# Optimization experiments

Measured on AMD Instinct MI355X. Metric: run time of the kernel, lower is better.

Reference implementation:

```python
"""One inference step of a 2-layer hybrid decoder trunk, applied to a prompt group and a sample
group that share every weight array.

Per layer (sandwich RMSNorm around both sub-layers):
  h = RMSNorm(x); z = h @ w_in (single combined projection, columns partitioned among
  RG-LRU input, HGRN2 q/f/i/g, dilated-attention q/k/v of 12 heads, and 3 branch gates)
  branch A: causal depthwise conv (width 4) -> RG-LRU (8 block-diagonal gate blocks)
  branch B: HGRN2 gated linear recurrence, 4 heads with 128x128 matrix state, chunkwise scan
  branch C: dilated causal sliding-window attention, groups (128,1),(512,4),(2048,16),
            4 heads per group, strided key gather, groups merged by softmax denominators
  mixed = sum_k sigmoid(gate_k) * (branch_k @ w_br_k); x += RMSNorm(mixed @ w_out)
  x += RMSNorm(relu(RMSNorm(x) @ w_mlp_up)^2 @ w_mlp_down)

Inputs
  x_prompt      (BATCH, SEQ, D_MODEL)            positions 0..SEQ-1
  x_sample      (DEC_BATCH, DEC_SEQ, D_MODEL)    positions PAST_LEN..PAST_LEN+DEC_SEQ-1
  state_conv    (DEPTH, DEC_BATCH, CONV_W-1, LRU_WIDTH)     last 3 pre-conv RG-LRU inputs
  state_lru     (DEPTH, DEC_BATCH, LRU_WIDTH)               RG-LRU hidden vector
  state_hgrn    (DEPTH, DEC_BATCH, HG_HEADS, HG_DK, HG_DV)  HGRN2 matrix state
  cache_win128  (DEPTH, DEC_BATCH, min(128, PAST_LEN), 2, DIL_HPG, DIL_DH)   k/v rows, group (128,1)
  cache_win512  (DEPTH, DEC_BATCH, min(512, PAST_LEN), 2, DIL_HPG, DIL_DH)   k/v rows, group (512,4)
  cache_win2048 (DEPTH, DEC_BATCH, min(2048, PAST_LEN), 2, DIL_HPG, DIL_DH)  k/v rows, group (2048,16)
  weights stacked over DEPTH.
Output tuple
  y_prompt (BATCH, SEQ, D_MODEL), y_sample (DEC_BATCH, DEC_SEQ, D_MODEL),
  conv_p (DEPTH, BATCH, 3, LRU_WIDTH), conv_s (DEPTH, DEC_BATCH, 3, LRU_WIDTH),
  lru_p (DEPTH, BATCH, LRU_WIDTH), lru_s (DEPTH, DEC_BATCH, LRU_WIDTH),
  hgrn_p (DEPTH, BATCH, 4, 128, 128), hgrn_s (DEPTH, DEC_BATCH, 4, 128, 128),
  win128_p (DEPTH, BATCH, min(128, SEQ), 2, 4, 64), win128_s (DEPTH, DEC_BATCH, min(128, PAST_LEN), 2, 4, 64),
  win512_p, win512_s, win2048_p, win2048_s (same pattern with 512 / 2048).
"""
import jax, jax.numpy as jnp
from jax import lax

D_MODEL = 1024
BATCH = 1
SEQ = 16384
DEPTH = 2
DEC_BATCH = 32
DEC_SEQ = 8
PAST_LEN = 16384

LRU_WIDTH = D_MODEL // 2
LRU_BLOCKS = 8
LRU_BD = LRU_WIDTH // LRU_BLOCKS
CONV_W = 4
LRU_C = 8.0
HG_HEADS = 4
HG_DK = 128
HG_DV = 128
HG_WIDTH = HG_HEADS * HG_DK
HG_CHUNK = 64
DIL_GROUPS = ((128, 1), (512, 4), (2048, 16))
N_GROUPS = 3
DIL_HPG = 4
DIL_DH = 64
DIL_HEADS = N_GROUPS * DIL_HPG
DIL_WIDTH = DIL_HEADS * DIL_DH
DIL_OUT = DIL_HPG * DIL_DH
DIL_QB = 128
N_BRANCH = 3
D_FF = 4 * D_MODEL
EPS = 1e-6
NEG = -1e30
SPLIT_SIZES = (LRU_WIDTH,) + (HG_WIDTH,) * 4 + (DIL_WIDTH,) * 3 + (N_BRANCH * D_MODEL,)
N_IN = sum(SPLIT_SIZES)
F32 = jnp.float32


def _rmsnorm(x, g):
    xf = x.astype(F32)
    y = xf * lax.rsqrt(jnp.mean(xf * xf, axis=-1, keepdims=True) + EPS)
    return (y * g.astype(F32)).astype(x.dtype)


def _masked_softmax(s, valid):
    s = jnp.where(valid, s, NEG)
    m = jnp.max(s, axis=-1, keepdims=True)
    p = jnp.where(valid, jnp.exp(s - m), 0.0)
    l = jnp.sum(p, axis=-1, keepdims=True)
    return p / l, (m + jnp.log(l))[..., 0]


def _lin_comb(left, right):
    a1, b1 = left
    a2, b2 = right
    return a1 * a2, a2 * b1 + b2


def _rglru(u, conv_st, h0, pos0, conv_w, conv_b, wr, br, wi, bi, lam):
    bsz, t_len, width = u.shape
    ext = jnp.concatenate([conv_st.astype(u.dtype), u], axis=1)
    xc = conv_b + sum(ext[:, j:j + t_len] * conv_w[j] for j in range(CONV_W))
    conv_new = ext[:, t_len:]
    xf = xc.astype(F32)
    xb = xf.reshape(bsz, t_len, LRU_BLOCKS, LRU_BD)
    r = jax.nn.sigmoid(jnp.einsum('btnd,nde->btne', xb, wr.astype(F32)).reshape(bsz, t_len, width) + br.astype(F32))
    i = jax.nn.sigmoid(jnp.einsum('btnd,nde->btne', xb, wi.astype(F32)).reshape(bsz, t_len, width) + bi.astype(F32))
    log_a = -LRU_C * r * jax.nn.softplus(-lam.astype(F32))
    pos = pos0 + jnp.arange(t_len)
    mult = jnp.where((pos == 0)[None, :, None], 1.0, jnp.sqrt(-jnp.expm1(2.0 * log_a)))
    a_cum, b_cum = lax.associative_scan(_lin_comb, (jnp.exp(log_a), mult * i * xf), axis=1)
    hs = b_cum + a_cum * h0.astype(F32)[:, None]
    return hs.astype(u.dtype), conv_new, hs[:, -1].astype(h0.dtype)


def _chunk_gated_scan(q, k, v, log_f, s0):
    bsz, t_len, nh, dk = q.shape
    dv = v.shape[-1]
    c = min(HG_CHUNK, t_len)
    n = -(-t_len // c)
    pad = n * c - t_len

    def to_chunks(z):
        z = jnp.pad(z, ((0, 0), (0, pad), (0, 0), (0, 0)))
        return z.reshape(bsz, n, c, nh, z.shape[-1]).swapaxes(0, 1)

    causal = jnp.tril(jnp.ones((c, c), dtype=bool))[None, :, :, None, None]

    def step(state, blk):
        qc, kc, vc, gc = blk
        b = jnp.cumsum(gc, axis=1)
        diff = b[:, :, None] - b[:, None, :]
        decay = jnp.where(causal, jnp.exp(jnp.where(causal, diff, 0.0)), 0.0)
        attn = jnp.einsum('bthd,btshd,bshd->bhts', qc, decay, kc)
        o = jnp.einsum('bhts,bshv->bthv', attn, vc) + jnp.einsum('bthd,bhdv->bthv', qc * jnp.exp(b), state)
        b_last = b[:, -1]
        state = jnp.exp(b_last)[..., None] * state + jnp.einsum('bshd,bshv->bhdv', kc * jnp.exp(b_last[:, None] - b), vc)
        return state, o

    s_fin, o = lax.scan(step, s0, (to_chunks(q), to_chunks(k), to_chunks(v), to_chunks(log_f)))
    o = o.swapaxes(0, 1).reshape(bsz, n * c, nh, dv)[:, :t_len]
    return o, s_fin


def _hgrn2(q_raw, f_raw, i_raw, g_raw, s0, lb, norm_g):
    bsz, t_len, _ = q_raw.shape
    shp = (bsz, t_len, HG_HEADS, HG_DK)
    q = jax.nn.silu(q_raw.astype(F32)).reshape(shp)
    zf = f_raw.astype(F32)
    lbf = lb.astype(F32)
    log_f = jnp.log(lbf + (1.0 - lbf) * jax.nn.sigmoid(zf)).reshape(shp)
    k = ((1.0 - lbf) * jax.nn.sigmoid(-zf)).reshape(shp)
    v = i_raw.astype(F32).reshape(bsz, t_len, HG_HEADS, HG_DV)
    o, s_fin = _chunk_gated_scan(q, k, v, log_f, s0.astype(F32))
    o = o * lax.rsqrt(jnp.mean(o * o, axis=-1, keepdims=True) + EPS) * norm_g.astype(F32)
    o = o.reshape(bsz, t_len, HG_WIDTH) * jax.nn.silu(g_raw.astype(F32))
    return o.astype(q_raw.dtype), s_fin.astype(s0.dtype)


def _dilated_prompt(q, k, v, window, dil):
    bsz, s_len, nh, dh = q.shape
    reach = window // dil
    span = dil * DIL_QB
    s_pad = -(-s_len // span) * span
    m_len = s_pad // dil
    nb = m_len // DIL_QB

    def to_sub(z):
        z = jnp.pad(z.astype(F32), ((0, 0), (0, s_pad - s_len), (0, 0), (0, 0)))
        z = z.reshape(bsz, m_len, dil, nh, dh).transpose(0, 2, 1, 3, 4)
        return z.reshape(bsz, dil, nb, DIL_QB, nh, dh)

    def with_prev(z):
        prev = jnp.concatenate([jnp.zeros_like(z[:, :, :1]), z[:, :, :-1]], axis=2)
        return jnp.concatenate([prev, z], axis=3)

    qs = to_sub(q)
    kk = with_prev(to_sub(k))
    vv = with_prev(to_sub(v))
    s = jnp.einsum('brnqhd,brnkhd->brnhqk', qs, kk)
    qi = jnp.arange(DIL_QB)[:, None]
    kj = jnp.arange(2 * DIL_QB)[None, :] - DIL_QB
    dist = qi - kj
    blk = jnp.arange(nb)[:, None, None] * DIL_QB
    valid = (dist >= 0) & (dist <= reach) & (blk + kj >= 0)
    p, lse = _masked_softmax(s, valid[None, None, :, None])
    o = jnp.einsum('brnhqk,brnkhd->brnqhd', p, vv)
    o = o.reshape(bsz, dil, m_len, nh, dh).transpose(0, 2, 1, 3, 4).reshape(bsz, s_pad, nh, dh)
    lse = lse.transpose(0, 1, 2, 4, 3).reshape(bsz, dil, m_len, nh).transpose(0, 2, 1, 3).reshape(bsz, s_pad, nh)
    return o[:, :s_len], lse[:, :s_len]


def _dilated_decode(q, k, v, buf, window, dil):
    t_len = q.shape[1]
    w_len = buf.shape[1]
    kc = jnp.concatenate([buf[:, :, 0], k.astype(buf.dtype)], axis=1)
    vc = jnp.concatenate([buf[:, :, 1], v.astype(buf.dtype)], axis=1)
    n_keys = window // dil + 1
    idx = w_len + jnp.arange(t_len)[:, None] - dil * jnp.arange(n_keys)[None, :]
    valid = idx >= 0
    idx = jnp.maximum(idx, 0)
    kg = kc[:, idx].astype(F32)
    vg = vc[:, idx].astype(F32)
    s = jnp.einsum('bthd,btkhd->bthk', q, kg)
    p, lse = _masked_softmax(s, valid[None, :, None, :])
    o = jnp.einsum('bthk,btkhd->bthd', p, vg)
    new_buf = jnp.stack([kc, vc], axis=2)[:, t_len:]
    return o, lse, new_buf


def _dilated(q_c, k_c, v_c, bufs):
    bsz, t_len, _ = q_c.shape
    shp = (bsz, t_len, DIL_HEADS, DIL_DH)
    q = q_c.astype(F32).reshape(shp) * (DIL_DH ** -0.5)
    k = k_c.reshape(shp)
    v = v_c.reshape(shp)
    outs, lses, new_bufs = [], [], []
    for g, (window, dil) in enumerate(DIL_GROUPS):
        sl = slice(g * DIL_HPG, (g + 1) * DIL_HPG)
        if bufs is None:
            o, lse = _dilated_prompt(q[:, :, sl], k[:, :, sl], v[:, :, sl], window, dil)
            kv = jnp.stack([k[:, :, sl], v[:, :, sl]], axis=2)
            new_bufs.append(kv[:, t_len - min(window, t_len):])
        else:
            o, lse, nbuf = _dilated_decode(q[:, :, sl], k[:, :, sl], v[:, :, sl], bufs[g], window, dil)
            new_bufs.append(nbuf)
        outs.append(o)
        lses.append(lse)
    w = jax.nn.softmax(jnp.stack(lses, axis=0), axis=0)
    o = jnp.sum(w[..., None] * jnp.stack(outs, axis=0), axis=0)
    return o.reshape(bsz, t_len, DIL_OUT).astype(q_c.dtype), tuple(new_bufs)


def _layer(x, pos0, conv_st, lru_st, hg_st, bufs, lb, lw):
    (n_mix_pre, n_mix_post, n_mlp_pre, n_mlp_post, w_in, b_gate, conv_w, conv_b, lru_wr, lru_br,
     lru_wi, lru_bi, lru_lambda, hg_norm, w_br_a, w_br_b, w_br_c, w_out, w_up, w_down) = lw
    bsz, t_len, _ = x.shape
    h = _rmsnorm(x, n_mix_pre)
    z = h @ w_in
    cuts, acc = [], 0
    for size in SPLIT_SIZES[:-1]:
        acc += size
        cuts.append(acc)
    u_a, q_b, f_b, i_b, g_b, q_c, k_c, v_c, gate_pre = jnp.split(z, cuts, axis=-1)
    y_a, conv_new, lru_new = _rglru(u_a, conv_st, lru_st, pos0, conv_w, conv_b, lru_wr, lru_br, lru_wi, lru_bi, lru_lambda)
    y_b, hg_new = _hgrn2(q_b, f_b, i_b, g_b, hg_st, lb, hg_norm)
    y_c, bufs_new = _dilated(q_c, k_c, v_c, bufs)
    gates = jax.nn.sigmoid((gate_pre + b_gate).astype(F32)).astype(x.dtype).reshape(bsz, t_len, N_BRANCH, D_MODEL)
    mixed = gates[:, :, 0] * (y_a @ w_br_a) + gates[:, :, 1] * (y_b @ w_br_b) + gates[:, :, 2] * (y_c @ w_br_c)
    x = x + _rmsnorm(mixed @ w_out, n_mix_post)
    hm = _rmsnorm(x, n_mlp_pre)
    x = x + _rmsnorm(jnp.square(jax.nn.relu(hm @ w_up)) @ w_down, n_mlp_post)
    return x, conv_new, lru_new, hg_new, bufs_new


def setup_inputs(seed: int = 0) -> dict:
    key = jax.random.key(seed)
    keys = jax.random.split(key, 40)
    counter = [0]

    def nxt():
        counter[0] += 1
        return keys[counter[0] - 1]

    def nrm(shape, scale):
        return jax.random.normal(nxt(), shape, jnp.float32) * scale

    def gain(shape):
        return 1.0 + nrm(shape, 0.02)

    wc = [min(w, PAST_LEN) for w, _ in DIL_GROUPS]
    x_prompt = nrm((BATCH, SEQ, D_MODEL), 1.0)
    x_sample = nrm((DEC_BATCH, DEC_SEQ, D_MODEL), 1.0)
    state_conv = nrm((DEPTH, DEC_BATCH, CONV_W - 1, LRU_WIDTH), 1.0)
    state_lru = nrm((DEPTH, DEC_BATCH, LRU_WIDTH), 0.5)
    state_hgrn = nrm((DEPTH, DEC_BATCH, HG_HEADS, HG_DK, HG_DV), 0.3)
    cache_win128 = nrm((DEPTH, DEC_BATCH, wc[0], 2, DIL_HPG, DIL_DH), 1.0)
    cache_win512 = nrm((DEPTH, DEC_BATCH, wc[1], 2, DIL_HPG, DIL_DH), 1.0)
    cache_win2048 = nrm((DEPTH, DEC_BATCH, wc[2], 2, DIL_HPG, DIL_DH), 1.0)
    norm_mix_pre = gain((DEPTH, D_MODEL))
    norm_mix_post = gain((DEPTH, D_MODEL))
    norm_mlp_pre = gain((DEPTH, D_MODEL))
    norm_mlp_post = gain((DEPTH, D_MODEL))
    w_in = nrm((DEPTH, D_MODEL, N_IN), D_MODEL ** -0.5)
    b_gate = nrm((DEPTH, N_BRANCH * D_MODEL), 0.01)
    conv_w = nrm((DEPTH, CONV_W, LRU_WIDTH), CONV_W ** -0.5)
    conv_b = nrm((DEPTH, LRU_WIDTH), 0.01)
    lru_wr = nrm((DEPTH, LRU_BLOCKS, LRU_BD, LRU_BD), LRU_BD ** -0.5)
    lru_br = nrm((DEPTH, LRU_WIDTH), 0.01)
    lru_wi = nrm((DEPTH, LRU_BLOCKS, LRU_BD, LRU_BD), LRU_BD ** -0.5)
    lru_bi = nrm((DEPTH, LRU_WIDTH), 0.01)
    a0 = jax.random.uniform(nxt(), (DEPTH, LRU_WIDTH), jnp.float32, 0.9, 0.999)
    s_a = a0 ** (1.0 / LRU_C)
    lru_lambda = jnp.log(s_a) - jnp.log1p(-s_a)
    hgrn_lb_raw = nrm((DEPTH, HG_WIDTH), 0.5)
    hgrn_norm = gain((DEPTH, HG_DV))
    w_br_a = nrm((DEPTH, LRU_WIDTH, D_MODEL), LRU_WIDTH ** -0.5)
    w_br_b = nrm((DEPTH, HG_WIDTH, D_MODEL), HG_WIDTH ** -0.5)
    w_br_c = nrm((DEPTH, DIL_OUT, D_MODEL), DIL_OUT ** -0.5)
    w_out = nrm((DEPTH, D_MODEL, D_MODEL), D_MODEL ** -0.5)
    w_mlp_up = nrm((DEPTH, D_MODEL, D_FF), D_MODEL ** -0.5)
    w_mlp_down = nrm((DEPTH, D_FF, D_MODEL), D_FF ** -0.5)
    return {'x_prompt': x_prompt, 'x_sample': x_sample, 'state_conv': state_conv, 'state_lru': state_lru,
            'state_hgrn': state_hgrn, 'cache_win128': cache_win128, 'cache_win512': cache_win512,
            'cache_win2048': cache_win2048, 'norm_mix_pre': norm_mix_pre, 'norm_mix_post': norm_mix_post,
            'norm_mlp_pre': norm_mlp_pre, 'norm_mlp_post': norm_mlp_post, 'w_in': w_in, 'b_gate': b_gate,
            'conv_w': conv_w, 'conv_b': conv_b, 'lru_wr': lru_wr, 'lru_br': lru_br, 'lru_wi': lru_wi,
            'lru_bi': lru_bi, 'lru_lambda': lru_lambda, 'hgrn_lb_raw': hgrn_lb_raw, 'hgrn_norm': hgrn_norm,
            'w_br_a': w_br_a, 'w_br_b': w_br_b, 'w_br_c': w_br_c, 'w_out': w_out,
            'w_mlp_up': w_mlp_up, 'w_mlp_down': w_mlp_down}


def reference(x_prompt, x_sample, state_conv, state_lru, state_hgrn, cache_win128, cache_win512, cache_win2048,
              norm_mix_pre, norm_mix_post, norm_mlp_pre, norm_mlp_post, w_in, b_gate, conv_w, conv_b,
              lru_wr, lru_br, lru_wi, lru_bi, lru_lambda, hgrn_lb_raw, hgrn_norm, w_br_a, w_br_b, w_br_c,
              w_out, w_mlp_up, w_mlp_down):
    lb_soft = jax.nn.softmax(hgrn_lb_raw.astype(F32), axis=0)
    lb_all = jnp.cumsum(lb_soft, axis=0) - lb_soft[0]
    bp = x_prompt.shape[0]
    dt = x_prompt.dtype
    yp, ys = x_prompt, x_sample
    new_p = [[] for _ in range(6)]
    new_s = [[] for _ in range(6)]
    for l in range(DEPTH):
        lw = (norm_mix_pre[l], norm_mix_post[l], norm_mlp_pre[l], norm_mlp_post[l], w_in[l], b_gate[l],
              conv_w[l], conv_b[l], lru_wr[l], lru_br[l], lru_wi[l], lru_bi[l], lru_lambda[l], hgrn_norm[l],
              w_br_a[l], w_br_b[l], w_br_c[l], w_out[l], w_mlp_up[l], w_mlp_down[l])
        yp, c_p, h_p, s_p, b_p = _layer(
            yp, 0,
            jnp.zeros((bp, CONV_W - 1, LRU_WIDTH), dt),
            jnp.zeros((bp, LRU_WIDTH), dt),
            jnp.zeros((bp, HG_HEADS, HG_DK, HG_DV), dt),
            None, lb_all[l], lw)
        ys, c_s, h_s, s_s, b_s = _layer(
            ys, PAST_LEN, state_conv[l], state_lru[l], state_hgrn[l],
            (cache_win128[l], cache_win512[l], cache_win2048[l]), lb_all[l], lw)
        for lst, val in zip(new_p, (c_p, h_p, s_p) + b_p):
            lst.append(val)
        for lst, val in zip(new_s, (c_s, h_s, s_s) + b_s):
            lst.append(val)
    conv_p, lru_p, hgrn_p, win128_p, win512_p, win2048_p = [jnp.stack(v, axis=0) for v in new_p]
    conv_s, lru_s, hgrn_s, win128_s, win512_s, win2048_s = [jnp.stack(v, axis=0) for v in new_s]
    return (yp, ys, conv_p, conv_s, lru_p, lru_s, hgrn_p, hgrn_s,
            win128_p, win128_s, win512_p, win512_s, win2048_p, win2048_s)
```

## Files before the change

kernel.hip:

```cpp
#include <hip/hip_runtime.h>
#include <stdint.h>

typedef unsigned short bf16_t;
#define DEV __device__ __forceinline__

DEV float bf2f(bf16_t b) { return __uint_as_float(((unsigned)b) << 16); }
typedef float f32x2c __attribute__((ext_vector_type(2)));
typedef __bf16 bf16x2c __attribute__((ext_vector_type(2)));
DEV unsigned cvt_pk_bf16_hw(float lo, float hi) { const f32x2c v = {lo, hi}; return __builtin_bit_cast(unsigned, __builtin_convertvector(v, bf16x2c)); }
DEV bf16_t f2bf(float f) { return (bf16_t)(cvt_pk_bf16_hw(f, 0.f) & 0xffffu); }
DEV float sigmoidf_(float x) { return 1.f / (1.f + expf(-x)); }
DEV float dpp_f(float v, const int ctrl_sel) {
    int r;
    if (ctrl_sel == 0) r = __builtin_amdgcn_update_dpp(0, __float_as_int(v), 0xB1, 0xf, 0xf, true);
    else if (ctrl_sel == 1) r = __builtin_amdgcn_update_dpp(0, __float_as_int(v), 0x4E, 0xf, 0xf, true);
    else if (ctrl_sel == 2) r = __builtin_amdgcn_update_dpp(0, __float_as_int(v), 0x141, 0xf, 0xf, true);
    else r = __builtin_amdgcn_update_dpp(0, __float_as_int(v), 0x140, 0xf, 0xf, true);
    return __int_as_float(r);
}
DEV float row16_sum(float v) { v += dpp_f(v, 0); v += dpp_f(v, 1); v += dpp_f(v, 2); v += dpp_f(v, 3); return v; }
DEV float row16_max(float v) { v = fmaxf(v, dpp_f(v, 0)); v = fmaxf(v, dpp_f(v, 1)); v = fmaxf(v, dpp_f(v, 2)); v = fmaxf(v, dpp_f(v, 3)); return v; }
DEV float wave_sum(float v) { v = row16_sum(v); v += __shfl_xor(v, 16); v += __shfl_xor(v, 32); return v; }
DEV float wave_max(float v) { v = row16_max(v); v = fmaxf(v, __shfl_xor(v, 16)); v = fmaxf(v, __shfl_xor(v, 32)); return v; }

constexpr int MP = 16384, MS = 256, MT = MP + MS;
constexpr int DM = 1024, NIN = 7936, DFF = 4096, YK = 1280;
constexpr int ZC_UA = 0, ZC_QB = 512, ZC_FB = 1024, ZC_IB = 1536, ZC_GB = 2048, ZC_QC = 2560, ZC_KC = 3328, ZC_VC = 4096, ZC_GATE = 4864;
constexpr int NB = 32, NT = 8;
constexpr size_t O_Y = 0, O_CONVP = 17039360, O_CONVS = 17042432, O_LRUP = 17140736, O_LRUS = 17141760, O_HGP = 17174528, O_HGS = 17305600,
                 O_W128P = 21499904, O_W128S = 21630976, O_W512P = 25825280, O_W512S = 26349568, O_W2048P = 43126784, O_W2048S = 45223936;
constexpr size_t MiB = 1u << 20;
constexpr size_t WS_W = 1 * MiB, WS_WL = 40 * MiB;
constexpr size_t W_IN = 0, W_BR = 16 * MiB, W_OUT = 19 * MiB, W_UP = 21 * MiB, W_DN = 29 * MiB;
constexpr size_t WS_XN = 82 * MiB, WS_Z = 116 * MiB, WS_Y = 368 * MiB, WS_MIX = 409 * MiB, WS_OB = 442 * MiB, WS_X1 = 475 * MiB, WS_X2 = 540 * MiB,
                 WS_HID = 605 * MiB, WS_XC = 735 * MiB, WS_LA = 768 * MiB, WS_LB = 801 * MiB, WS_HRAW = 834 * MiB;

#include <hip/hip_cooperative_groups.h>
namespace pg8 {
#define PG8_LAS __attribute__((address_space(3)))
typedef unsigned short bf16_t;
typedef short bf16x8 __attribute__((ext_vector_type(8)));
typedef float f32x4 __attribute__((ext_vector_type(4)));
typedef unsigned u32x4 __attribute__((ext_vector_type(4)));
constexpr int BM = 256, BK = 64, HALF = 128, HTB = HALF * BK * 2  , STAGE_BYTES = 8 * HTB, NXCD = 8, WGM = 4;

__host__ __device__ __forceinline__ int lds_byte(int r, int c) { const int st = (r >> 4) * 2 + (c >> 5), rr = r & 15, cc = c & 31, ob = rr * 64 + cc * 2; return st * 1024 + (ob ^ (((ob >> 9) & 1) << 5)); }
__host__ __device__ __forceinline__ void stage_rc(int b, int& R, int& C) { const int st = b / 1024, sb = b % 1024, swz = sb ^ (((sb >> 9) & 1) << 5); R = (st >> 1) * 16 + swz / 64; C = (st & 1) * 32 + (swz % 64) / 2; }
__host__ __device__ __forceinline__ int perm32(int rho) { const int n = rho >> 4, i = rho & 15; return 8 * (i >> 2) + 4 * n + (i & 3); }

__device__ __forceinline__ unsigned cvt_pk_bf16(float lo, float hi) { return ::cvt_pk_bf16_hw(lo, hi); }
struct Unit { int pm, pn, k0, nt, split; };
struct Gemm { const bf16_t* A; const bf16_t* Bt; int M, N, K; };

struct StaticOrder {
    int nM, nN, nwg, G, c, ntK;
    __host__ __device__ void init(int M, int N, int G_, int c_, int K_ = 0) { nM = M / BM; nN = N / BM; nwg = nM * nN; G = G_; c = c_; ntK = K_ / BK; }
    __host__ __device__ bool next(int i, Unit& u) const {
        const long L = (long)i * G + c; if (L >= nwg) return false;
        int wgid = (int)L; { const int q = nwg / NXCD, r = nwg % NXCD, xcd = wgid % NXCD, off = wgid / NXCD; wgid = (xcd < r ? xcd * (q + 1) : r * (q + 1) + (xcd - r) * q) + off; }
        const int nig = WGM * nN, gid = wgid / nig, fm = gid * WGM, gsz = (nM - fm) < WGM ? (nM - fm) : WGM;
        u.pm = fm + ((wgid % nig) % gsz); u.pn = (wgid % nig) / gsz; u.k0 = 0; u.nt = ntK; u.split = 0; return true;
    }
    __device__ __forceinline__ void a_ready(const Unit&) const {}
    __device__ __forceinline__ void done(const Unit&) const {}
};
struct Finisher { const float* part; int nks; bf16_t* dst; int ld; int act; };
struct SplitOrder {
    StaticOrder P; int npieces, npn, c; Finisher fin;
    __host__ __device__ void init(int Mp, int N, int G_, int c_, int K_, int npn_, int nsplit_) { P.init(Mp, N, G_, c_, K_); c = c_; npn = npn_; npieces = npn_ * nsplit_; fin.part = nullptr; }
    __host__ __device__ bool next(int i, Unit& u) const {
        if (c < npieces) { if (i == 0) { u.pm = P.nM; u.pn = c % npn; u.k0 = (c / npn) * 4; u.nt = 4; u.split = 1; return true; } return P.next(i - 1, u); }
        return P.next(i, u);
    }
    __device__ __forceinline__ void a_ready(const Unit& u) const {
        if (fin.part == nullptr || !u.split) return;
        int tid = threadIdx.x; asm volatile("" : "+v"(tid));
        const int colb = u.k0 * BK;
#pragma unroll 4
        for (int i = 0; i < 32; ++i) { const int idx4 = i * 512 + tid, row = idx4 >> 6, c4 = idx4 & 63;
            const float* p = fin.part + (size_t)row * fin.ld + colb + c4 * 4; f32x4 s = *(const f32x4*)p;
            for (int ks = 1; ks < fin.nks; ++ks) s = s + *(const f32x4*)(p + (size_t)ks * 256 * fin.ld);
            if (fin.act == 1) {
#pragma unroll
                for (int j = 0; j < 4; ++j) { const float a = fmaxf(s[j], 0.f); s[j] = a * a; } }
            unsigned w0 = cvt_pk_bf16(s[0], s[1]), w1 = cvt_pk_bf16(s[2], s[3]);
            unsigned long long w = (unsigned long long)w0 | ((unsigned long long)w1 << 32);
            *(unsigned long long*)(fin.dst + (size_t)row * fin.ld + colb + c4 * 4) = w; }
        asm volatile("s_waitcnt vmcnt(0)" ::: "memory");
        __syncthreads();
        __builtin_amdgcn_fence(__ATOMIC_ACQUIRE, "agent");
        asm volatile("s_waitcnt vmcnt(0)" ::: "memory");
        __syncthreads();
    }
    __device__ __forceinline__ void done(const Unit&) const {}
};
__device__ __forceinline__ float fsig(float x) { return __builtin_amdgcn_rcpf(1.f + __expf(-x)); }
__device__ __forceinline__ float bflo(unsigned w) { return __uint_as_float(w << 16); }
__device__ __forceinline__ float bfhi(unsigned w) { return __uint_as_float(w & 0xffff0000u); }
typedef unsigned u32x2 __attribute__((ext_vector_type(2)));
__device__ __forceinline__ unsigned pk_u8x4(float a, float b, float c, float d) { unsigned r = 0u; r = __builtin_amdgcn_cvt_pk_u8_f32(a * 255.f, 0, r); r = __builtin_amdgcn_cvt_pk_u8_f32(b * 255.f, 1, r); r = __builtin_amdgcn_cvt_pk_u8_f32(c * 255.f, 2, r); r = __builtin_amdgcn_cvt_pk_u8_f32(d * 255.f, 3, r); return r; }
__device__ __forceinline__ float gq(unsigned w, const int k) { return fmaxf((float)((w >> (8 * k)) & 0xffu), 0.5f); }
constexpr int ZP = 7936;
struct EpiZ {
    static constexpr bool PERM = true, AFTER_DRAIN = false, HOOK = false;
    bf16_t* Z; const float* bgate; bf16_t* GF;
    __device__ __forceinline__ void operator()(const f32x4 (&acc)[2][2][4][2], const Unit& u, int wr, int wc, int fr, int fq) const {
        const int colt = u.pn * BM;
        const int mode = colt >= 4864 ? 3 : (((colt >= 512 && colt < 1024) || (colt >= 2048 && colt < 2560)) ? 1 : ((colt >= 2560 && colt < 3328) ? 2 : 0));
        const int row0 = u.pm * BM + wr * 64 + fr, col0 = colt + wc * 32 + 8 * fq;
        f32x4 bv[2][2];
#pragma unroll
        for (int bj = 0; bj < 2; ++bj)
#pragma unroll
            for (int n = 0; n < 2; ++n) bv[bj][n] = mode == 3 ? *(const f32x4*)(bgate + (col0 - 4864) + bj * HALF + 4 * n) : (f32x4){0.f, 0.f, 0.f, 0.f};
        int row0l = row0; asm volatile("" : "+v"(row0l));
        int tidl = (wr * 4 + wc) * 64 + fq * 16 + fr; asm volatile("" : "+v"(tidl));
#pragma unroll
        for (int ai = 0; ai < 2; ++ai)
#pragma unroll
            for (int m = 0; m < 4; ++m) { bf16_t* rowp = (bf16_t*)((char*)Z + (unsigned)(((row0l + ai * HALF + m * 16) * ZP + col0) * 2));
#pragma unroll
                for (int bj = 0; bj < 2; ++bj) { f32x4 v0 = acc[ai][bj][m][0] + bv[bj][0], v1 = acc[ai][bj][m][1] + bv[bj][1];
                    if (mode == 3) {
#pragma unroll
                        for (int j = 0; j < 4; ++j) { v0[j] = fsig(v0[j]); v1[j] = fsig(v1[j]); } }
                    else if (mode == 1) {
#pragma unroll
                        for (int j = 0; j < 4; ++j) { v0[j] = v0[j] * fsig(v0[j]); v1[j] = v1[j] * fsig(v1[j]); } }
                    else if (mode == 2) { v0 = v0 * 0.125f; v1 = v1 * 0.125f; }
                    u32x4 w; w.x = cvt_pk_bf16(v0[0], v0[1]); w.y = cvt_pk_bf16(v0[2], v0[3]); w.z = cvt_pk_bf16(v1[0], v1[1]); w.w = cvt_pk_bf16(v1[2], v1[3]);
                    if (mode == 3) { u32x2 g8; g8.x = pk_u8x4(v0[0], v0[1], v0[2], v0[3]); g8.y = pk_u8x4(v1[0], v1[1], v1[2], v1[3]);
                        *(u32x2*)((char*)GF + ((size_t)(((u.pn - 19) * 65 + u.pm) * 16 + ai * 8 + m * 2 + bj) * 512 + tidl) * 8) = g8; }
                    else *(u32x4*)(rowp + bj * HALF) = w; } }
    }
};
template <int ACT  > struct EpiBf {
    static constexpr bool PERM = true, AFTER_DRAIN = false, HOOK = false;
    bf16_t* O; int ldc; float* OS;
    __device__ __forceinline__ void operator()(const f32x4 (&acc)[2][2][4][2], const Unit& u, int wr, int wc, int fr, int fq) const {
        const int row0 = u.pm * BM + wr * 64 + fr, col0 = u.pn * BM + wc * 32 + 8 * fq;
        if (u.split) {
            int r0 = wr * 64 + fr; asm volatile("" : "+v"(r0));
            float* ps = OS + (size_t)(u.k0 >> 2) * 256 * ldc;
#pragma unroll
            for (int ai = 0; ai < 2; ++ai)
#pragma unroll
                for (int m = 0; m < 4; ++m) { float* rowp = (float*)((char*)ps + (unsigned)(((r0 + ai * HALF + m * 16) * ldc + col0) * 4));
#pragma unroll
                    for (int bj = 0; bj < 2; ++bj) { *(f32x4*)(rowp + bj * HALF) = acc[ai][bj][m][0]; *(f32x4*)(rowp + bj * HALF + 4) = acc[ai][bj][m][1]; } }
            return;
        }
        int row0l = row0; asm volatile("" : "+v"(row0l));
#pragma unroll
        for (int ai = 0; ai < 2; ++ai)
#pragma unroll
            for (int m = 0; m < 4; ++m) { bf16_t* rowp = (bf16_t*)((char*)O + (unsigned)(((row0l + ai * HALF + m * 16) * ldc + col0) * 2));
#pragma unroll
                for (int bj = 0; bj < 2; ++bj) { f32x4 v0 = acc[ai][bj][m][0], v1 = acc[ai][bj][m][1];
                    if (ACT == 1) {
#pragma unroll
                        for (int j = 0; j < 4; ++j) { const float a = fmaxf(v0[j], 0.f), b = fmaxf(v1[j], 0.f); v0[j] = a * a; v1[j] = b * b; } }
                    u32x4 w; w.x = cvt_pk_bf16(v0[0], v0[1]); w.y = cvt_pk_bf16(v0[2], v0[3]); w.z = cvt_pk_bf16(v1[0], v1[1]); w.w = cvt_pk_bf16(v1[2], v1[3]);
                    *(u32x4*)(rowp + bj * HALF) = w; } }
    }
};
struct EpiMix {
    static constexpr bool PERM = true, AFTER_DRAIN = false, HOOK = true;
    const bf16_t* GF; bf16_t* O; float* PS;
    __device__ __forceinline__ void hook(f32x4 (&acc)[2][2][4][2], const Unit& u, int wr, int wc, int fr, int fq, int t) const {
        const int seg = t == 8 ? 0 : 1;
        int tidl = (wr * 4 + wc) * 64 + fq * 16 + fr; asm volatile("" : "+v"(tidl));
        const char* ga_p = (const char*)GF + ((size_t)(((seg * 4 + u.pn) * 65 + u.pm) * 16) * 512 + tidl) * 8; const char* gb_p = ga_p + (size_t)4 * 65 * 16 * 512 * 8;
#pragma unroll
        for (int ai = 0; ai < 2; ++ai)
#pragma unroll
            for (int m = 0; m < 4; ++m) {
#pragma unroll
                for (int bj = 0; bj < 2; ++bj) { const u32x2 ga = *(const u32x2*)(ga_p + (ai * 8 + m * 2 + bj) * 4096), gb = *(const u32x2*)(gb_p + (ai * 8 + m * 2 + bj) * 4096);
                    f32x4 r0, r1;
#pragma unroll
                    for (int k = 0; k < 4; ++k) { r0[k] = gq(ga.x, k) * __builtin_amdgcn_rcpf(gq(gb.x, k)); r1[k] = gq(ga.y, k) * __builtin_amdgcn_rcpf(gq(gb.y, k)); }
                    acc[ai][bj][m][0] = acc[ai][bj][m][0] * r0; acc[ai][bj][m][1] = acc[ai][bj][m][1] * r1; }
                if (m == 3) asm volatile("" ::: "memory"); }
    }
    __device__ __forceinline__ void operator()(const f32x4 (&acc)[2][2][4][2], const Unit& u, int wr, int wc, int fr, int fq) const {
        int row0 = u.pm * BM + wr * 64 + fr; const int col0 = u.pn * BM + wc * 32 + 8 * fq;
        asm volatile("" : "+v"(row0));
        int tidl = (wr * 4 + wc) * 64 + fq * 16 + fr; asm volatile("" : "+v"(tidl));
        if (u.split) {
            const int br = u.k0 >= 16 ? 2 : (u.k0 >= 8 ? 1 : 0);
            float* ps = PS + (size_t)(u.k0 >> 2) * (256 * 1024);
#pragma unroll
            for (int ai = 0; ai < 2; ++ai)
#pragma unroll
                for (int m = 0; m < 4; ++m) { const int row = row0 + ai * HALF + m * 16;
                    float* rowp = (float*)((char*)ps + (unsigned)(((row - u.pm * BM) * 1024 + col0) * 4));
#pragma unroll
                    for (int bj = 0; bj < 2; ++bj) { const u32x2 g = *(const u32x2*)((const char*)GF + ((size_t)(((br * 4 + u.pn) * 65 + u.pm) * 16 + ai * 8 + m * 2 + bj) * 512 + tidl) * 8);
                        f32x4 v0 = acc[ai][bj][m][0], v1 = acc[ai][bj][m][1];
#pragma unroll
                        for (int k = 0; k < 4; ++k) { v0[k] *= gq(g.x, k) * (1.f / 255.f); v1[k] *= gq(g.y, k) * (1.f / 255.f); }
                        *(f32x4*)(rowp + bj * HALF) = v0; *(f32x4*)(rowp + bj * HALF + 4) = v1; }
                    asm volatile("" ::: "memory"); }
            return;
        }
#pragma unroll
        for (int ai = 0; ai < 2; ++ai)
#pragma unroll
            for (int m = 0; m < 4; ++m) { const int row = row0 + ai * HALF + m * 16; bf16_t* rowp = (bf16_t*)((char*)O + (unsigned)((row * 1024 + col0) * 2));
#pragma unroll
                for (int bj = 0; bj < 2; ++bj) { const u32x2 g = *(const u32x2*)((const char*)GF + ((size_t)(((8 + u.pn) * 65 + u.pm) * 16 + ai * 8 + m * 2 + bj) * 512 + tidl) * 8);
                    f32x4 v0 = acc[ai][bj][m][0], v1 = acc[ai][bj][m][1];
#pragma unroll
                    for (int k = 0; k < 4; ++k) { v0[k] *= gq(g.x, k) * (1.f / 255.f); v1[k] *= gq(g.y, k) * (1.f / 255.f); }
                    u32x4 w; w.x = cvt_pk_bf16(v0[0], v0[1]); w.y = cvt_pk_bf16(v0[2], v0[3]); w.z = cvt_pk_bf16(v1[0], v1[1]); w.w = cvt_pk_bf16(v1[2], v1[3]);
                    *(u32x4*)(rowp + bj * HALF) = w; }
                asm volatile("" ::: "memory"); }
    }
};
template <class Epi, class Sched, bool ALIGN_EPI = false, bool SP2 = false>
__device__ __forceinline__ void gemm_phase(PG8_LAS unsigned char* lds, const Gemm g, const Sched& S, const Epi& E) {
    int tid_ = threadIdx.x; asm volatile("" : "+v"(tid_));
    const int tid = tid_, wid = __builtin_amdgcn_readfirstlane(tid >> 6), lane = tid & 63, wr = wid >> 2, wc = wid & 3, fr = lane & 15, fq = lane >> 4;
    const int K = g.K;
    unsigned voffA[2], voffB[2];
#pragma unroll
    for (int i = 0; i < 2; ++i) { int R, C; stage_rc(tid * 16 + i * 8192, R, C); const int Rb = Epi::PERM ? ((R & ~31) + perm32(R & 31)) : R;
        voffA[i] = (unsigned)(R * K + C) * 2u; voffB[i] = (unsigned)(Rb * K + C) * 2u; }
    const size_t kstep = (size_t)(BK * 2);
    const size_t hstep = (size_t)HALF * K * 2;
    const size_t tstep = 2 * hstep;
    const unsigned ldsw = (unsigned)wid * 1024u;
    const int aoff = lds_byte(wr * 64 + fr, fq * 8), boff = lds_byte(wc * 32 + fr, fq * 8);
#define PG8_SA(b, h) (((b) * 2 + (h)) * HTB)
#define PG8_SB(b, h) ((4 + (b) * 2 + (h)) * HTB)
#define PG8_STAGE(bufoff, gbase, voff) do { _Pragma("unroll") for (int _i = 0; _i < 2; ++_i) \
        __builtin_amdgcn_global_load_lds((const unsigned*)((const char*)(gbase) + (voff)[_i]), (PG8_LAS unsigned*)(lds + (bufoff) + ldsw + _i * 8192), 16, 0, 0); } while (0)
#define PG8_LDA(dst, b, h) do { _Pragma("unroll") for (int m = 0; m < 4; ++m) _Pragma("unroll") for (int k = 0; k < 2; ++k) dst[m][k] = *(const PG8_LAS bf16x8*)(lds + PG8_SA(b, h) + aoff + m * 2048 + k * 1024); } while (0)
#define PG8_LDB(dst, b, h) do { _Pragma("unroll") for (int n = 0; n < 2; ++n) _Pragma("unroll") for (int k = 0; k < 2; ++k) dst[n][k] = *(const PG8_LAS bf16x8*)(lds + PG8_SB(b, h) + boff + n * 2048 + k * 1024); } while (0)
#define PG8_MMA(ai, bj, At, Bt) do { __builtin_amdgcn_s_setprio(1); _Pragma("unroll") for (int m = 0; m < 4; ++m) _Pragma("unroll") for (int n = 0; n < 2; ++n) _Pragma("unroll") for (int k = 0; k < 2; ++k) \
        acc[ai][bj][m][n] = __builtin_amdgcn_mfma_f32_16x16x32_bf16(Bt[n][k], At[m][k], acc[ai][bj][m][n], 0, 0, 0); __builtin_amdgcn_s_setprio(0); } while (0)
#define PG8_WAIT_V(n) asm volatile("s_waitcnt vmcnt(" #n ")" ::: "memory")
#define PG8_WAIT_L(n) asm volatile("s_waitcnt lgkmcnt(" #n ")" ::: "memory")
#define PG8_BAR __builtin_amdgcn_s_barrier()
#define PG8_SCHED __builtin_amdgcn_sched_barrier(0)
    Unit cur, nxt; int ui = 0;
    if (!S.next(0, cur)) return;
    f32x4 acc[2][2][4][2];
#pragma unroll
    for (int a = 0; a < 2; ++a)
#pragma unroll
        for (int b = 0; b < 2; ++b)
#pragma unroll
            for (int m = 0; m < 4; ++m)
#pragma unroll
                for (int n = 0; n < 2; ++n) acc[a][b][m][n] = (f32x4){0.f, 0.f, 0.f, 0.f};
    bf16x8 At[4][2], B0[2][2], B1[2][2];
    const char* cA = (const char*)g.A + (size_t)cur.pm * tstep + (size_t)cur.k0 * kstep; const char* cB = (const char*)g.Bt + (size_t)cur.pn * tstep + (size_t)cur.k0 * kstep;
    S.a_ready(cur);
    if constexpr (SP2) {
        PG8_STAGE(PG8_SB(0, 0), cB, voffB); PG8_STAGE(PG8_SB(0, 1), cB + hstep, voffB); PG8_STAGE(PG8_SA(0, 0), cA, voffA); PG8_STAGE(PG8_SA(0, 1), cA + hstep, voffA);
        if (wr == 1) PG8_BAR;
        PG8_WAIT_V(2); PG8_BAR;
        PG8_STAGE(PG8_SB(1, 0), cB + kstep, voffB); PG8_STAGE(PG8_SA(1, 0), cA + kstep, voffA); PG8_STAGE(PG8_SB(1, 1), cB + hstep + kstep, voffB);
        PG8_WAIT_V(6); PG8_BAR;
    } else {
        PG8_STAGE(PG8_SB(0, 0), cB, voffB); PG8_STAGE(PG8_SA(0, 0), cA, voffA); PG8_STAGE(PG8_SB(0, 1), cB + hstep, voffB); PG8_STAGE(PG8_SA(0, 1), cA + hstep, voffA);
        if (wr == 1) PG8_BAR;
        PG8_WAIT_V(4); PG8_BAR;
        PG8_STAGE(PG8_SB(1, 0), cB + kstep, voffB); PG8_STAGE(PG8_SA(1, 0), cA + kstep, voffA); PG8_STAGE(PG8_SB(1, 1), cB + hstep + kstep, voffB);
        PG8_WAIT_V(6); PG8_BAR;
    }
    for (;;) {
        const bool has_next = S.next(ui + 1, nxt);
        const char* nA = has_next ? (const char*)g.A + (size_t)nxt.pm * tstep + (size_t)nxt.k0 * kstep : cA; const char* nB = has_next ? (const char*)g.Bt + (size_t)nxt.pn * tstep + (size_t)nxt.k0 * kstep : cB;
        const int nt = cur.nt;
        for (int t = 0; t < nt; t += 2) {
            if constexpr (Epi::HOOK) { if (t == 8 || t == 16) { PG8_SCHED; E.hook(acc, cur, wr, wc, fr, fq, t); PG8_SCHED; } }
            const bool last = (t == nt - 2);
            const char* a1 = cA + (size_t)(t + 1) * kstep;
            const char* a2 = last ? nA : cA + (size_t)(t + 2) * kstep; const char* b2 = last ? nB : cB + (size_t)(t + 2) * kstep;
            const char* a3 = a2 + kstep; const char* b3 = b2 + kstep;
            if (last && has_next) S.a_ready(nxt);
            if constexpr (SP2) {
            PG8_LDB(B0, 0, 0); PG8_LDB(B1, 0, 1); PG8_SCHED; PG8_LDA(At, 0, 0); PG8_STAGE(PG8_SA(1, 1), a1 + hstep, voffA);
            PG8_WAIT_V(8); PG8_WAIT_L(0); PG8_BAR; PG8_MMA(0, 0, At, B0); PG8_MMA(0, 1, At, B1); PG8_BAR; PG8_SCHED;
            PG8_LDA(At, 0, 1); PG8_STAGE(PG8_SB(0, 0), b2, voffB); PG8_STAGE(PG8_SB(0, 1), b2 + hstep, voffB); PG8_STAGE(PG8_SA(0, 0), a2, voffA);
            PG8_WAIT_V(8); PG8_WAIT_L(0); PG8_BAR; PG8_MMA(1, 0, At, B0); PG8_MMA(1, 1, At, B1); PG8_BAR; PG8_SCHED;
            PG8_LDB(B0, 1, 0); PG8_LDB(B1, 1, 1); PG8_SCHED; PG8_LDA(At, 1, 0); PG8_STAGE(PG8_SA(0, 1), a2 + hstep, voffA);
            PG8_WAIT_V(8); PG8_WAIT_L(0); PG8_BAR; PG8_MMA(0, 0, At, B0); PG8_MMA(0, 1, At, B1); PG8_BAR; PG8_SCHED;
            PG8_LDA(At, 1, 1); PG8_STAGE(PG8_SB(1, 0), b3, voffB); PG8_STAGE(PG8_SB(1, 1), b3 + hstep, voffB); PG8_STAGE(PG8_SA(1, 0), a3, voffA);
            PG8_WAIT_V(8); PG8_WAIT_L(0); PG8_BAR; PG8_MMA(1, 0, At, B0); PG8_MMA(1, 1, At, B1); PG8_BAR; PG8_SCHED;
            } else {
            PG8_LDB(B0, 0, 0); PG8_SCHED; PG8_LDA(At, 0, 0); PG8_STAGE(PG8_SA(1, 1), a1 + hstep, voffA);
            PG8_WAIT_L(8); PG8_BAR; PG8_WAIT_L(0); PG8_MMA(0, 0, At, B0); PG8_BAR; PG8_SCHED;
            PG8_LDB(B1, 0, 1); PG8_STAGE(PG8_SB(0, 0), b2, voffB);
            PG8_BAR; PG8_WAIT_L(0); PG8_MMA(0, 1, At, B1); PG8_BAR;
            PG8_LDA(At, 0, 1); PG8_STAGE(PG8_SA(0, 0), a2, voffA);
            PG8_BAR; PG8_WAIT_L(0); PG8_MMA(1, 0, At, B0); PG8_BAR; PG8_SCHED;
            PG8_STAGE(PG8_SB(0, 1), b2 + hstep, voffB);
            PG8_WAIT_V(6); PG8_BAR; PG8_MMA(1, 1, At, B1); PG8_BAR;
            PG8_LDB(B0, 1, 0); PG8_SCHED; PG8_LDA(At, 1, 0); PG8_STAGE(PG8_SA(0, 1), a2 + hstep, voffA);
            PG8_WAIT_L(8); PG8_BAR; PG8_WAIT_L(0); PG8_MMA(0, 0, At, B0); PG8_BAR; PG8_SCHED;
            PG8_LDB(B1, 1, 1); PG8_STAGE(PG8_SB(1, 0), b3, voffB);
            PG8_BAR; PG8_WAIT_L(0); PG8_MMA(0, 1, At, B1); PG8_BAR;
            PG8_LDA(At, 1, 1); PG8_STAGE(PG8_SA(1, 0), a3, voffA);
            PG8_BAR; PG8_WAIT_L(0); PG8_MMA(1, 0, At, B0); PG8_BAR; PG8_SCHED;
            PG8_STAGE(PG8_SB(1, 1), b3 + hstep, voffB);
            PG8_WAIT_V(6); PG8_BAR; PG8_MMA(1, 1, At, B1); PG8_BAR;
            }
        }
        if constexpr (ALIGN_EPI) { if (wr == 0) PG8_BAR; }
        if constexpr (!Epi::AFTER_DRAIN) { E(acc, cur, wr, wc, fr, fq); S.done(cur); }
        if (!has_next) break;
#pragma unroll
        for (int a = 0; a < 2; ++a)
#pragma unroll
            for (int b = 0; b < 2; ++b)
#pragma unroll
                for (int m = 0; m < 4; ++m)
#pragma unroll
                    for (int n = 0; n < 2; ++n) acc[a][b][m][n] = (f32x4){0.f, 0.f, 0.f, 0.f};
        cur = nxt; cA = nA; cB = nB; ++ui;
        if constexpr (ALIGN_EPI) { if (wr == 1) PG8_BAR; }
    }
    PG8_WAIT_V(0);
    if constexpr (!ALIGN_EPI) { if (wr == 0) PG8_BAR; }
    PG8_BAR;
    if constexpr (Epi::AFTER_DRAIN) { E.fused(acc, cur, wr, wc, fr, fq, lds, wid, lane); S.done(cur); }
#undef PG8_SA
#undef PG8_SB
#undef PG8_STAGE
#undef PG8_LDA
#undef PG8_LDB
#undef PG8_MMA
#undef PG8_WAIT_V
#undef PG8_WAIT_L
#undef PG8_BAR
#undef PG8_SCHED
}
}
#define LAS __attribute__((address_space(3)))
constexpr int NWAVES = 8;
constexpr size_t WS_LAGG = 870 * MiB;
constexpr size_t WS_LHIN = 871 * MiB;
constexpr size_t WS_LRUW = 872 * MiB;
typedef float f32x4v __attribute__((ext_vector_type(4)));
typedef unsigned u32x4v __attribute__((ext_vector_type(4)));
typedef unsigned u32x2v __attribute__((ext_vector_type(2)));
DEV unsigned pk2(float lo, float hi) { return cvt_pk_bf16_hw(lo, hi); }
DEV int tid_opaque() { int t = threadIdx.x; asm volatile("" : "+v"(t)); return t; }
DEV void lds_wait() { asm volatile("s_waitcnt lgkmcnt(0)" ::: "memory"); }

DEV void wt_item(const float* __restrict__ W, int N, bf16_t* __restrict__ WT, int P, int koff, const float* __restrict__ scale, LAS float* scr, int item, int lane) {
    const int nblk = N / 64, kb = item / nblk, nb = item % nblk, k0 = 64 * kb, n0 = 64 * nb;
    { float v[64];
#pragma unroll
      for (int i = 0; i < 64; ++i) v[i] = __builtin_nontemporal_load(W + (size_t)(k0 + i) * N + n0 + lane);
      const float sc0 = scale ? scale[k0 + lane] : 1.f;
#pragma unroll
      for (int i = 0; i < 64; ++i) scr[i * 65 + lane] = v[i] * __shfl(sc0, i); }
    lds_wait();
    const int c = lane & 7;
#pragma unroll
    for (int j = 0; j < 8; ++j) { const int n = (lane >> 3) + 8 * j; const LAS float* s = scr + (8 * c) * 65 + n;
        u32x4v o; o.x = pk2(s[0 * 65], s[1 * 65]); o.y = pk2(s[2 * 65], s[3 * 65]); o.z = pk2(s[4 * 65], s[5 * 65]); o.w = pk2(s[6 * 65], s[7 * 65]);
        *(u32x4v*)(WT + (size_t)(n0 + n) * P + koff + k0 + 8 * c) = o; }
    lds_wait();
}
DEV void xn_finish(const f32x4v (&v)[4], bf16_t* __restrict__ o, int lane) {
    float s = 0.f;
#pragma unroll
    for (int j = 0; j < 4; ++j) s += (v[j].x * v[j].x + v[j].y * v[j].y) + (v[j].z * v[j].z + v[j].w * v[j].w);
    const float rinv = rsqrtf(wave_sum(s) * (1.f / DM) + 1e-6f);
    u32x2v* o8 = (u32x2v*)o + lane;
#pragma unroll
    for (int j = 0; j < 4; ++j) { u32x2v w; w.x = pk2(v[j].x * rinv, v[j].y * rinv); w.y = pk2(v[j].z * rinv, v[j].w * rinv); o8[64 * j] = w; }
}
DEV void xn_row(const float* __restrict__ x, bf16_t* __restrict__ o, int lane) {
    const f32x4v* xr = (const f32x4v*)x + lane; f32x4v v[4]; float s = 0.f;
#pragma unroll
    for (int j = 0; j < 4; ++j) { v[j] = xr[64 * j]; s += (v[j].x * v[j].x + v[j].y * v[j].y) + (v[j].z * v[j].z + v[j].w * v[j].w); }
    const float rinv = rsqrtf(wave_sum(s) * (1.f / DM) + 1e-6f);
    u32x2v* o8 = (u32x2v*)o + lane;
#pragma unroll
    for (int j = 0; j < 4; ++j) { u32x2v w; w.x = pk2(v[j].x * rinv, v[j].y * rinv); w.y = pk2(v[j].z * rinv, v[j].w * rinv); o8[64 * j] = w; }
}
struct EltRow { u32x2v o[4]; f32x4v x[4]; };
DEV void elt_load(EltRow& r, const float* __restrict__ x, const bf16_t* __restrict__ O, int lane) {
    const u32x2v* orow = (const u32x2v*)O + lane; const f32x4v* xr = (const f32x4v*)x + lane;
#pragma unroll
    for (int j = 0; j < 4; ++j) { r.o[j] = __builtin_nontemporal_load(orow + 64 * j); r.x[j] = __builtin_nontemporal_load(xr + 64 * j); }
}
DEV void elt_load_f32(EltRow& r, f32x4v (&of)[4], const float* __restrict__ x, const float* __restrict__ O, int nks, int lane) {
    const f32x4v* orow = (const f32x4v*)O + lane; const f32x4v* xr = (const f32x4v*)x + lane;
#pragma unroll
    for (int j = 0; j < 4; ++j) { of[j] = orow[64 * j]; r.x[j] = xr[64 * j]; }
    for (int ks = 1; ks < nks; ++ks) { orow += 65536;
#pragma unroll
        for (int j = 0; j < 4; ++j) of[j] += orow[64 * j]; }
}
DEV void elt_finish(const f32x4v (&o)[4], const f32x4v (&x)[4], const f32x4v (&gv)[4], float* __restrict__ xout, bf16_t* __restrict__ xn, int lane) {
    float s = 0.f;
#pragma unroll
    for (int j = 0; j < 4; ++j) s += (o[j].x * o[j].x + o[j].y * o[j].y) + (o[j].z * o[j].z + o[j].w * o[j].w);
    const float rinv = rsqrtf(wave_sum(s) * (1.f / DM) + 1e-6f);
    f32x4v v[4]; float s2 = 0.f;
#pragma unroll
    for (int j = 0; j < 4; ++j) { v[j] = x[j] + o[j] * rinv * gv[j]; s2 += (v[j].x * v[j].x + v[j].y * v[j].y) + (v[j].z * v[j].z + v[j].w * v[j].w); }
    f32x4v* xo = (f32x4v*)xout + lane;
    if (xn == nullptr) {
#pragma unroll
        for (int j = 0; j < 4; ++j) __builtin_nontemporal_store(v[j], xo + 64 * j);
        return;
    }
    const float rinv2 = rsqrtf(wave_sum(s2) * (1.f / DM) + 1e-6f);
    u32x2v* o8 = (u32x2v*)xn + lane;
#pragma unroll
    for (int j = 0; j < 4; ++j) { __builtin_nontemporal_store(v[j], xo + 64 * j); u32x2v w; w.x = pk2(v[j].x * rinv2, v[j].y * rinv2); w.y = pk2(v[j].z * rinv2, v[j].w * rinv2); o8[64 * j] = w; }
}
constexpr size_t WS_OS3 = 933 * MiB, WS_OS5 = 937 * MiB;
constexpr size_t WS_PSM = 966 * MiB, WS_PSH = 972 * MiB;
constexpr size_t WS_GF = 735 * MiB;
constexpr size_t WS_CTL = 0;
DEV void phase_prologue(const float* const* in, float* out, unsigned char* ws, LAS unsigned char* lds, int G, int c) {
    const int tid = tid_opaque(), lane = tid & 63, wave = tid >> 6;
    if (wave < 4) {
        const int gw = c * 4 + wave, NGW = G * 4;
        LAS float* scr = (LAS float*)(lds + wave * 16896);
        constexpr int I_IN = 16 * 124, I_BA = 8 * 16, I_BC = 4 * 16, I_OUT = 16 * 16, I_UP = 16 * 64, I_DN = 64 * 16, I_L = I_IN + 2 * I_BA + I_BC + I_OUT + I_UP + I_DN;
        for (int it = gw; it < 2 * I_L; it += NGW) {
            const int l = it / I_L; int r = it % I_L; unsigned char* wl = ws + WS_W + (size_t)l * WS_WL;
            if (r < I_IN) { wt_item(in[12] + (size_t)l * DM * NIN, NIN, (bf16_t*)(wl + W_IN), DM, 0, in[8] + l * DM, scr, r, lane); continue; } r -= I_IN;
            if (r < I_BA) { wt_item(in[23] + (size_t)l * 512 * DM, DM, (bf16_t*)(wl + W_BR), YK, 0, nullptr, scr, r, lane); continue; } r -= I_BA;
            if (r < I_BA) { wt_item(in[24] + (size_t)l * 512 * DM, DM, (bf16_t*)(wl + W_BR), YK, 512, nullptr, scr, r, lane); continue; } r -= I_BA;
            if (r < I_BC) { wt_item(in[25] + (size_t)l * 256 * DM, DM, (bf16_t*)(wl + W_BR), YK, 1024, nullptr, scr, r, lane); continue; } r -= I_BC;
            if (r < I_OUT) { wt_item(in[26] + (size_t)l * DM * DM, DM, (bf16_t*)(wl + W_OUT), DM, 0, nullptr, scr, r, lane); continue; } r -= I_OUT;
            if (r < I_UP) { wt_item(in[27] + (size_t)l * DM * DFF, DFF, (bf16_t*)(wl + W_UP), DM, 0, in[10] + l * DM, scr, r, lane); continue; } r -= I_UP;
            wt_item(in[28] + (size_t)l * DFF * DM, DM, (bf16_t*)(wl + W_DN), DFF, 0, nullptr, scr, r, lane);
        }
        bf16_t* XN = (bf16_t*)(ws + WS_XN);
        for (int m = gw; m < MT; m += 2 * NGW) {
            const int m1 = m + NGW; const float* x0 = m < MP ? in[0] + (size_t)m * DM : in[1] + (size_t)(m - MP) * DM;
            const float* x1 = m1 < MP ? in[0] + (size_t)m1 * DM : in[1] + (size_t)(m1 - MP) * DM;
            f32x4v a0[4], a1[4];
#pragma unroll
            for (int j = 0; j < 4; ++j) { a0[j] = ((const f32x4v*)x0)[lane + 64 * j]; if (m1 < MT) a1[j] = ((const f32x4v*)x1)[lane + 64 * j]; }
            xn_finish(a0, XN + (size_t)m * DM, lane);
            if (m1 < MT) xn_finish(a1, XN + (size_t)m1 * DM, lane);
        }
        { bf16_t* lw = (bf16_t*)(ws + WS_LRUW);
          for (int i = c * 256 + tid; i < 2 * 2 * 8 * 4096; i += G * 256) { const int d = i & 63, e = (i >> 6) & 63, n = (i >> 12) & 7, k = (i >> 15) & 1, l = i >> 16;
              lw[i] = f2bf(in[k ? 18 : 16][((size_t)(l * 8 + n) * 64 + d) * 64 + e]); } }
    }
    unsigned* qctr = (unsigned*)(ws + WS_CTL);
    for (;;) {
        unsigned q = 0; if (lane == 0) q = __hip_atomic_fetch_add(qctr, 1u, __ATOMIC_RELAXED, __HIP_MEMORY_SCOPE_AGENT);
        q = (unsigned)__builtin_amdgcn_readfirstlane((int)q);
        if (q >= 5376u) break;
        const int g = q < 256u ? 0 : (q < 1280u ? 1 : 2); const unsigned ql = q - (g == 0 ? 0u : (g == 1 ? 256u : 1280u));
        const unsigned blk4 = g == 0 ? 16384u : (g == 1 ? 65536u : 262144u), lim4 = blk4 - 1024u;
        const f32x4v* src = (const f32x4v*)in[5 + g] + 1024 + (size_t)ql * 4096; f32x4v* dst = (f32x4v*)(out + (g == 0 ? O_W128S : (g == 1 ? O_W512S : O_W2048S))) + (size_t)ql * 4096;
        const unsigned inblk = (ql * 4096u) & (blk4 - 1u);
#pragma unroll 1
        for (int it8 = 0; it8 < 8; ++it8) { f32x4v v[8];
#pragma unroll
            for (int k = 0; k < 8; ++k) { const unsigned j = (unsigned)(it8 * 8 + k) * 64u + lane; if (inblk + j < lim4) v[k] = __builtin_nontemporal_load(src + j); }
#pragma unroll
            for (int k = 0; k < 8; ++k) { const unsigned j = (unsigned)(it8 * 8 + k) * 64u + lane; if (inblk + j < lim4) __builtin_nontemporal_store(v[k], dst + j); } }
    }
}
DEV void phase_elt(const float* xp, const float* xs, const bf16_t* O, const float* OS, int nks, const float* g, float* xout, bf16_t* XN, int G, int c) {
    const int tid = tid_opaque(), lane = tid & 63, wave = tid >> 6, gw = c * NWAVES + wave, NGW = G * NWAVES;
    f32x4v gv[4];
#pragma unroll
    for (int j = 0; j < 4; ++j) gv[j] = ((const f32x4v*)g)[lane + 64 * j];
    EltRow r0, r1;
    int m = gw;
    if (m < MP) elt_load(r0, xp + (size_t)m * DM, O + (size_t)m * DM, lane);
#pragma unroll 1
    for (; m < MP; m += 2 * NGW) {
        const int m1 = m + NGW, m2 = m + 2 * NGW;
        if (m1 < MP) elt_load(r1, xp + (size_t)m1 * DM, O + (size_t)m1 * DM, lane);
        { f32x4v o[4];
#pragma unroll
          for (int j = 0; j < 4; ++j) { o[j].x = __uint_as_float(r0.o[j].x << 16); o[j].y = __uint_as_float(r0.o[j].x & 0xffff0000u); o[j].z = __uint_as_float(r0.o[j].y << 16); o[j].w = __uint_as_float(r0.o[j].y & 0xffff0000u); }
          elt_finish(o, r0.x, gv, xout + (size_t)m * DM, XN ? XN + (size_t)m * DM : nullptr, lane); }
        if (m2 < MP) elt_load(r0, xp + (size_t)m2 * DM, O + (size_t)m2 * DM, lane);
        if (m1 < MP) { f32x4v o[4];
#pragma unroll
          for (int j = 0; j < 4; ++j) { o[j].x = __uint_as_float(r1.o[j].x << 16); o[j].y = __uint_as_float(r1.o[j].x & 0xffff0000u); o[j].z = __uint_as_float(r1.o[j].y << 16); o[j].w = __uint_as_float(r1.o[j].y & 0xffff0000u); }
          elt_finish(o, r1.x, gv, xout + (size_t)m1 * DM, XN ? XN + (size_t)m1 * DM : nullptr, lane); }
    }
    for (int ms = gw; ms < MS; ms += NGW) { const int mm = MP + ms; f32x4v o[4];
        if (OS) { elt_load_f32(r0, o, xs + (size_t)ms * DM, OS + (size_t)ms * DM, nks, lane); }
        else { elt_load(r0, xs + (size_t)ms * DM, O + (size_t)mm * DM, lane);
#pragma unroll
          for (int j = 0; j < 4; ++j) { o[j].x = __uint_as_float(r0.o[j].x << 16); o[j].y = __uint_as_float(r0.o[j].x & 0xffff0000u); o[j].z = __uint_as_float(r0.o[j].y << 16); o[j].w = __uint_as_float(r0.o[j].y & 0xffff0000u); } }
        elt_finish(o, r0.x, gv, xout + (size_t)mm * DM, XN ? XN + (size_t)mm * DM : nullptr, lane); }
}

constexpr int XC_P = 516;
typedef short bf16x8l __attribute__((ext_vector_type(8)));
template <bool FINAL>
DEV void lru_item(const float* const* in, float* out, unsigned char* ws, LAS unsigned char* lds, int l, bool sample, int idx) {
    const int tid = tid_opaque(), c = tid, w = tid >> 6, lane = tid & 63, fr = lane & 15, fq = lane >> 4;
    const bf16_t* Z = (const bf16_t*)(ws + WS_Z); bf16_t* Y = (bf16_t*)(ws + WS_Y);
    LAS float* xc = (LAS float*)lds;
    const int T = sample ? 8 : 64, NMT = sample ? 1 : 4, row0 = sample ? MP + idx * 8 : idx * 64;
    { const float* cw = in[14] + (size_t)l * 4 * 512; const float cb = in[15][l * 512 + c];
      const float w0 = cw[c], w1 = cw[512 + c], w2 = cw[1024 + c], w3 = cw[1536 + c];
      float u0, u1, u2;
      if (sample) { const float* st = in[2] + ((size_t)l * 32 + idx) * 3 * 512; u0 = st[c]; u1 = st[512 + c]; u2 = st[1024 + c]; }
      else if (idx == 0) { u0 = 0.f; u1 = 0.f; u2 = 0.f; }
      else { u0 = bf2f(Z[(size_t)(row0 - 3) * NIN + c]); u1 = bf2f(Z[(size_t)(row0 - 2) * NIN + c]); u2 = bf2f(Z[(size_t)(row0 - 1) * NIN + c]); }
      if (!sample) { bf16_t ur[64];
#pragma unroll
          for (int t = 0; t < 64; ++t) ur[t] = Z[(size_t)(row0 + t) * NIN + c];
#pragma unroll
          for (int t = 0; t < 64; ++t) { const float u3 = bf2f(ur[t]); xc[t * XC_P + c] = cb + w0 * u0 + w1 * u1 + w2 * u2 + w3 * u3; u0 = u1; u1 = u2; u2 = u3; }
      } else {
#pragma unroll
          for (int t = 0; t < 8; ++t) { const float u3 = bf2f(Z[(size_t)(row0 + t) * NIN + c]); xc[t * XC_P + c] = cb + w0 * u0 + w1 * u1 + w2 * u2 + w3 * u3; u0 = u1; u1 = u2; u2 = u3; }
      }
      if (FINAL) {
          if (sample) { float* o = out + O_CONVS + ((size_t)l * 32 + idx) * 3 * 512; o[c] = u0; o[512 + c] = u1; o[1024 + c] = u2; }
          else if (idx == 255) { float* o = out + O_CONVP + (size_t)l * 3 * 512; o[c] = u0; o[512 + c] = u1; o[1024 + c] = u2; }
      } }
    bf16x8l bw[2][4][2];
    { const bf16_t* wb = (const bf16_t*)(ws + WS_LRUW) + ((size_t)(l * 2) * 8 + w) * 4096 + fr * 64 + fq * 8;
#pragma unroll
      for (int g = 0; g < 2; ++g)
#pragma unroll
          for (int nt = 0; nt < 4; ++nt)
#pragma unroll
              for (int ks = 0; ks < 2; ++ks) bw[g][nt][ks] = *(const bf16x8l*)(wb + (size_t)g * 8 * 4096 + nt * 16 * 64 + ks * 32); }
    float br[4], bi[4], sp[4], Hc[4], Ac[4];
#pragma unroll
    for (int nt = 0; nt < 4; ++nt) { const int cc = w * 64 + nt * 16 + fr;
        br[nt] = in[17][l * 512 + cc]; bi[nt] = in[19][l * 512 + cc]; { const float xl = __expf(-in[20][l * 512 + cc]);
          sp[nt] = -8.f * (xl < 0.1f ? xl * (1.f - xl * (0.5f - xl * (0.33333334f - xl * (0.25f - xl * (0.2f - xl * 0.16666667f))))) : __logf(1.f + xl)); } Ac[nt] = 1.f;
        Hc[nt] = FINAL ? (sample ? in[3][((size_t)l * 32 + idx) * 512 + cc] : ((const float*)(ws + WS_LHIN))[(size_t)idx * 512 + cc]) : 0.f; }
    __syncthreads();
#pragma unroll 1
    for (int mt = 0; mt < NMT; ++mt) {
        bf16x8l af[2];
#pragma unroll
        for (int ks = 0; ks < 2; ++ks) { const LAS f32x4v* xp = (const LAS f32x4v*)(xc + (mt * 16 + fr) * XC_P + w * 64 + ks * 32 + fq * 8);
            const f32x4v x0 = xp[0], x1 = xp[1]; u32x4v p; p.x = pk2(x0.x, x0.y); p.y = pk2(x0.z, x0.w); p.z = pk2(x1.x, x1.y); p.w = pk2(x1.z, x1.w);
            af[ks] = __builtin_bit_cast(bf16x8l, p); }
#pragma unroll
        for (int nt = 0; nt < 4; ++nt) {
            f32x4v rp = {0.f, 0.f, 0.f, 0.f}, ip = {0.f, 0.f, 0.f, 0.f};
#pragma unroll
            for (int ks = 0; ks < 2; ++ks) { rp = __builtin_amdgcn_mfma_f32_16x16x32_bf16(af[ks], bw[0][nt][ks], rp, 0, 0, 0); ip = __builtin_amdgcn_mfma_f32_16x16x32_bf16(af[ks], bw[1][nt][ks], ip, 0, 0, 0); }
            const int cc = w * 64 + nt * 16 + fr;
            float aj[4], bj[4];
#pragma unroll
            for (int j = 0; j < 4; ++j) { const int t = mt * 16 + fq * 4 + j;
                const float x = xc[t * XC_P + cc];
                const float r = __builtin_amdgcn_rcpf(1.f + __expf(-(rp[j] + br[nt]))), ig = __builtin_amdgcn_rcpf(1.f + __expf(-(ip[j] + bi[nt])));
                const float log_a = sp[nt] * r, a = __expf(log_a), x2 = 2.f * log_a;
                const float em = x2 > -0.25f ? -x2 * (1.f + x2 * (0.5f + x2 * (0.16666667f + x2 * (0.041666668f + x2 * (0.0083333333f + x2 * 0.0013888889f))))) : 1.f - a * a;
                const float mult = (!sample && idx == 0 && t == 0) ? 1.f : __builtin_sqrtf(em);
                const bool valid = t < T;
                aj[j] = valid ? a : 1.f; bj[j] = valid ? mult * ig * x : 0.f; }
            float A4 = aj[0] * aj[1] * aj[2] * aj[3], B4 = ((bj[0] * aj[1] + bj[1]) * aj[2] + bj[2]) * aj[3] + bj[3];
            { const float A1 = __shfl(A4, (lane - 16) & 63), B1 = __shfl(B4, (lane - 16) & 63); if (fq >= 1) { B4 = B1 * A4 + B4; A4 = A1 * A4; } }
            { const float A2 = __shfl(A4, (lane - 32) & 63), B2 = __shfl(B4, (lane - 32) & 63); if (fq >= 2) { B4 = B2 * A4 + B4; A4 = A2 * A4; } }
            const float At = __shfl(A4, 48 + fr), Bt = __shfl(B4, 48 + fr);
            if (FINAL) {
                const float Ae = __shfl(A4, (lane - 16) & 63), Be = __shfl(B4, (lane - 16) & 63);
                float h = fq == 0 ? Hc[nt] : Ae * Hc[nt] + Be;
#pragma unroll
                for (int j = 0; j < 4; ++j) { const int t = mt * 16 + fq * 4 + j; h = aj[j] * h + bj[j]; if (t < T) Y[(size_t)(row0 + t) * YK + cc] = f2bf(h); }
            }
            Hc[nt] = At * Hc[nt] + Bt; Ac[nt] *= At;
        }
    }
    if (FINAL) { if (sample && fq == 0) {
#pragma unroll
        for (int nt = 0; nt < 4; ++nt) out[O_LRUS + ((size_t)l * 32 + idx) * 512 + w * 64 + nt * 16 + fr] = Hc[nt]; } }
    else if (fq == 0) { float* ag = (float*)(ws + WS_LAGG) + (size_t)idx * 1024;
#pragma unroll
        for (int nt = 0; nt < 4; ++nt) { ag[w * 64 + nt * 16 + fr] = Ac[nt]; ag[512 + w * 64 + nt * 16 + fr] = Hc[nt]; } }
    __syncthreads();
}
DEV void lru_scan(float* out, unsigned char* ws, int l) {
    const int c = tid_opaque(); const float* ag = (const float*)(ws + WS_LAGG); float* hin = (float*)(ws + WS_LHIN);
    float h = 0.f;
#pragma unroll 1
    for (int j0 = 0; j0 < 256; j0 += 32) {
        float a[32], b[32];
#pragma unroll
        for (int k = 0; k < 32; ++k) { a[k] = ag[(size_t)(j0 + k) * 1024 + c]; b[k] = ag[(size_t)(j0 + k) * 1024 + 512 + c]; }
#pragma unroll
        for (int k = 0; k < 32; ++k) { hin[(size_t)(j0 + k) * 512 + c] = h; h = a[k] * h + b[k]; }
    }
    out[O_LRUP + (size_t)l * 512 + c] = h;
}
typedef short bf16x8v __attribute__((ext_vector_type(8)));
typedef short s16x4v __attribute__((ext_vector_type(4)));
constexpr size_t WS_OG = 873 * MiB;
constexpr size_t WS_LSE = 898 * MiB;
constexpr int AK_PITCH = 144, AV_PITCH = 528, AV_OFF = 256 * AK_PITCH;

constexpr int ABUF = 72704;
DEV void attn_prompt_item(unsigned char* ws, LAS unsigned char* lds0, int it) {
    const int tid = tid_opaque(), lane = tid & 63, w = tid >> 6, fr = lane & 15, fq = lane >> 4;
    const bf16_t* Z = (const bf16_t*)(ws + WS_Z);
    const int g = it >> 8, rem = it & 255, tile = rem >> 1, hp = rem & 1;
    const int dil = g == 0 ? 1 : (g == 1 ? 4 : 16), nb = 128 / dil, r = tile / nb, n = tile % nb;
    const int key = tid >> 1, part = tid & 1; int mk = 128 * (n - 1) + key; mk = mk < 0 ? 0 : mk;
    const int tq = (128 * n + 16 * w + fr) * dil + r;
    u32x4v kk[2][4], vv[2][4]; bf16x8v bq[2][2];
#pragma unroll
    for (int h2 = 0; h2 < 2; ++h2) { const int hd = g * 4 + 2 * hp + h2;
        const bf16_t* kp = Z + (size_t)(mk * dil + r) * NIN + ZC_KC + hd * 64 + part * 32;
#pragma unroll
        for (int j = 0; j < 4; ++j) { kk[h2][j] = *(const u32x4v*)(kp + 8 * j); vv[h2][j] = *(const u32x4v*)(kp + (ZC_VC - ZC_KC) + 8 * j); }
        const bf16_t* qp = Z + (size_t)tq * NIN + ZC_QC + hd * 64 + fq * 8; bq[h2][0] = *(const bf16x8v*)qp; bq[h2][1] = *(const bf16x8v*)(qp + 32); }
#pragma unroll
    for (int h2 = 0; h2 < 2; ++h2) {
        LAS unsigned char* lds = lds0 + h2 * ABUF; const int hh = 2 * hp + h2;
#pragma unroll
        for (int j = 0; j < 4; ++j) *(LAS u32x4v*)(lds + key * AK_PITCH + part * 64 + 16 * j) = kk[h2][j];
#pragma unroll
        for (int j = 0; j < 4; ++j) { const unsigned wv[4] = {vv[h2][j].x, vv[h2][j].y, vv[h2][j].z, vv[h2][j].w};
#pragma unroll
            for (int i = 0; i < 4; ++i) { const int d = part * 32 + 8 * j + 2 * i;
                *(LAS unsigned short*)(lds + AV_OFF + d * AV_PITCH + key * 2) = (unsigned short)(wv[i] & 0xffffu);
                *(LAS unsigned short*)(lds + AV_OFF + (d + 1) * AV_PITCH + key * 2) = (unsigned short)(wv[i] >> 16); } }
        __syncthreads();
        f32x4v s[9];
#pragma unroll
        for (int kbi = 0; kbi < 9; ++kbi) { const int kb = w + kbi; f32x4v a = {0.f, 0.f, 0.f, 0.f};
#pragma unroll
            for (int ks = 0; ks < 2; ++ks) { const bf16x8v ka = *(const LAS bf16x8v*)(lds + (kb * 16 + fr) * AK_PITCH + ks * 64 + fq * 16);
                a = __builtin_amdgcn_mfma_f32_16x16x32_bf16(ka, bq[h2][ks], a, 0, 0, 0); }
            s[kbi] = a; }
        float mx = -1e30f;
#pragma unroll
        for (int kbi = 0; kbi < 9; ++kbi)
#pragma unroll
            for (int j = 0; j < 4; ++j) { bool ok = !(n == 0 && w + kbi < 8);
                if (kbi == 0) ok = ok && (fr <= fq * 4 + j);
                if (kbi == 8) ok = ok && (fr >= fq * 4 + j);
                s[kbi][j] = ok ? s[kbi][j] : -1e30f; mx = fmaxf(mx, s[kbi][j]); }
        mx = fmaxf(mx, __shfl_xor(mx, 16)); mx = fmaxf(mx, __shfl_xor(mx, 32));
        float lsum = 0.f;
#pragma unroll
        for (int kbi = 0; kbi < 9; ++kbi)
#pragma unroll
            for (int j = 0; j < 4; ++j) { const float p = s[kbi][j] > -1e29f ? __expf(s[kbi][j] - mx) : 0.f; s[kbi][j] = p; lsum += p; }
        lsum += __shfl_xor(lsum, 16); lsum += __shfl_xor(lsum, 32);
        f32x4v o[4];
#pragma unroll
        for (int mb = 0; mb < 4; ++mb) o[mb] = (f32x4v){0.f, 0.f, 0.f, 0.f};
#pragma unroll
        for (int st = 0; st < 5; ++st) { const int kb0 = w + 2 * st, kb1 = st < 4 ? kb0 + 1 : kb0;
            bf16x8v bp; u32x4v bpw; bpw.x = pk2(s[2 * st][0], s[2 * st][1]); bpw.y = pk2(s[2 * st][2], s[2 * st][3]);
            if (st < 4) { bpw.z = pk2(s[2 * st + 1][0], s[2 * st + 1][1]); bpw.w = pk2(s[2 * st + 1][2], s[2 * st + 1][3]); } else { bpw.z = 0u; bpw.w = 0u; }
            bp = __builtin_bit_cast(bf16x8v, bpw);
#pragma unroll
            for (int mb = 0; mb < 4; ++mb) { const LAS unsigned char* vr = lds + AV_OFF + (mb * 16 + fr) * AV_PITCH + fq * 8;
                const u32x2v v0 = *(const LAS u32x2v*)(vr + kb0 * 32), v1 = *(const LAS u32x2v*)(vr + kb1 * 32);
                u32x4v av; av.x = v0.x; av.y = v0.y; av.z = v1.x; av.w = v1.y;
                o[mb] = __builtin_amdgcn_mfma_f32_16x16x32_bf16(__builtin_bit_cast(bf16x8v, av), bp, o[mb], 0, 0, 0); } }
        const float rl = 1.f / lsum;
        bf16_t* og = (bf16_t*)(ws + WS_OG) + ((size_t)g * MT + tq) * 256 + hh * 64 + fq * 4;
#pragma unroll
        for (int mb = 0; mb < 4; ++mb) { u32x2v wv; wv.x = pk2(o[mb][0] * rl, o[mb][1] * rl); wv.y = pk2(o[mb][2] * rl, o[mb][3] * rl); *(u32x2v*)(og + mb * 16) = wv; }
        if (fq == 0) ((float*)(ws + WS_LSE))[((size_t)g * MT + tq) * 4 + hh] = mx + __logf(lsum);
    }
    __syncthreads();
}

constexpr size_t WS_OGS = 989 * MiB, WS_LSES = 990 * MiB;
DEV void attn_sample_item(const float* const* in, unsigned char* ws, int l, int it, int lane) {
    const bf16_t* Z = (const bf16_t*)(ws + WS_Z);
    const int half = it & 1, i1 = it >> 1, g = i1 % 3, rs = i1 / 3, b = rs >> 3, t = rs & 7;
    const int dil = g == 0 ? 1 : (g == 1 ? 4 : 16), Wc = 128 * dil;
    const float* cache = in[5 + g] + ((size_t)l * 32 + b) * Wc * 512;
    const int hh = lane >> 4, dq = lane & 15, hd = g * 4 + hh;
    f32x4v q4;
    { const u32x2v w = *(const u32x2v*)(Z + (size_t)(MP + rs) * NIN + ZC_QC + hd * 64 + dq * 4);
      q4 = (f32x4v){__uint_as_float(w.x << 16), __uint_as_float(w.x & 0xffff0000u), __uint_as_float(w.y << 16), __uint_as_float(w.y & 0xffff0000u)}; }
    float m = -1e30f, lsum = 0.f; f32x4v acc = {0.f, 0.f, 0.f, 0.f};
    const int j0 = half ? 65 : 0, nj = half ? 64 : 65;
#pragma unroll 1
    for (int jb = 0; jb < nj; jb += 8) {
        f32x4v k4[8], v4[8];
#pragma unroll
        for (int u = 0; u < 8; ++u) { const int j = j0 + jb + u; const int jj = j < j0 + nj ? j : j0 + nj - 1; const int idx = dil * (128 - jj) + t;
            if (idx < Wc) { const float* rp = cache + (size_t)idx * 512 + hh * 64 + dq * 4; k4[u] = *(const f32x4v*)rp; v4[u] = *(const f32x4v*)(rp + 256); }
            else { const bf16_t* zp = Z + (size_t)(MP + b * 8 + idx - Wc) * NIN + hd * 64 + dq * 4; const u32x2v kw = *(const u32x2v*)(zp + ZC_KC), vw = *(const u32x2v*)(zp + ZC_VC);
                k4[u] = (f32x4v){__uint_as_float(kw.x << 16), __uint_as_float(kw.x & 0xffff0000u), __uint_as_float(kw.y << 16), __uint_as_float(kw.y & 0xffff0000u)};
                v4[u] = (f32x4v){__uint_as_float(vw.x << 16), __uint_as_float(vw.x & 0xffff0000u), __uint_as_float(vw.y << 16), __uint_as_float(vw.y & 0xffff0000u)}; } }
        float s[8]; float bm = m;
#pragma unroll
        for (int u = 0; u < 8; ++u) { float d = q4.x * k4[u].x + q4.y * k4[u].y + q4.z * k4[u].z + q4.w * k4[u].w; d = row16_sum(d);
            s[u] = (jb + u < nj) ? d : -1e30f; bm = fmaxf(bm, s[u]); }
        const float corr = __expf(m - bm); lsum *= corr; acc = acc * corr; m = bm;
#pragma unroll
        for (int u = 0; u < 8; ++u) { const float p = s[u] > -1e29f ? __expf(s[u] - bm) : 0.f; lsum += p; acc += v4[u] * p; }
    }
    const float rl = 1.f / lsum;
    { u32x2v wv; wv.x = pk2(acc.x * rl, acc.y * rl); wv.y = pk2(acc.z * rl, acc.w * rl);
      *(u32x2v*)((bf16_t*)(ws + WS_OGS) + (((size_t)half * 3 + g) * 256 + rs) * 256 + hh * 64 + dq * 4) = wv; }
    if (dq == 0) ((float*)(ws + WS_LSES))[(((size_t)half * 3 + g) * 256 + rs) * 4 + hh] = m + __logf(lsum);
}
DEV void attn_merge_sample(unsigned char* ws, int G, int c) {
    const int tid = tid_opaque(); const bf16_t* og = (const bf16_t*)(ws + WS_OGS); const float* lse = (const float*)(ws + WS_LSES); bf16_t* Y = (bf16_t*)(ws + WS_Y);
    for (int i = c * (NWAVES * 64) + tid; i < 256 * 4 * 8; i += G * NWAVES * 64) { const int d8 = i & 7, hh = (i >> 3) & 3, rs = i >> 5;
        float lv[6], mx = -1e30f;
#pragma unroll
        for (int p = 0; p < 6; ++p) { lv[p] = lse[((size_t)p * 256 + rs) * 4 + hh]; mx = fmaxf(mx, lv[p]); }
        float o[8], wsum = 0.f;
#pragma unroll
        for (int k = 0; k < 8; ++k) o[k] = 0.f;
#pragma unroll
        for (int p = 0; p < 6; ++p) { const float w = __expf(lv[p] - mx); wsum += w;
            const u32x4v a = *(const u32x4v*)(og + ((size_t)p * 256 + rs) * 256 + hh * 64 + d8 * 8); const unsigned aw[4] = {a.x, a.y, a.z, a.w};
#pragma unroll
            for (int k = 0; k < 4; ++k) { o[2 * k] += w * __uint_as_float(aw[k] << 16); o[2 * k + 1] += w * __uint_as_float(aw[k] & 0xffff0000u); } }
        const float rw = 1.f / wsum; u32x4v ov; ov.x = pk2(o[0] * rw, o[1] * rw); ov.y = pk2(o[2] * rw, o[3] * rw); ov.z = pk2(o[4] * rw, o[5] * rw); ov.w = pk2(o[6] * rw, o[7] * rw);
        *(u32x4v*)(Y + (size_t)(MP + rs) * YK + 1024 + hh * 64 + d8 * 8) = ov; }
}
DEV void attn_merge(unsigned char* ws, int G, int c, int wi_lo, int wi_hi) {
    const int tid = tid_opaque(), lane = tid & 63, wave = tid >> 6, gw = c * NWAVES + wave, NGW = G * NWAVES;
    const bf16_t* og = (const bf16_t*)(ws + WS_OG); const float* lse = (const float*)(ws + WS_LSE); bf16_t* Y = (bf16_t*)(ws + WS_Y);
    for (int wi0 = wi_lo + gw; wi0 < wi_hi; wi0 += 4 * NGW) {
        float l0[4], l1[4], l2[4]; u32x4v a[4], bb[4], cc[4];
#pragma unroll
        for (int k = 0; k < 4; ++k) { const int wi = wi0 + k * NGW; if (wi < wi_hi) { const int pr = wi * 8 + (lane >> 3), row = pr >> 2, hh = pr & 3, d8 = lane & 7;
            l0[k] = lse[(size_t)row * 4 + hh]; l1[k] = lse[((size_t)MT + row) * 4 + hh]; l2[k] = lse[((size_t)2 * MT + row) * 4 + hh];
            const size_t off = (size_t)row * 256 + hh * 64 + d8 * 8;
            a[k] = *(const u32x4v*)(og + off); bb[k] = *(const u32x4v*)(og + (size_t)MT * 256 + off); cc[k] = *(const u32x4v*)(og + (size_t)2 * MT * 256 + off); } }
#pragma unroll
        for (int k = 0; k < 4; ++k) { const int wi = wi0 + k * NGW; if (wi < wi_hi) { const int pr = wi * 8 + (lane >> 3), row = pr >> 2, hh = pr & 3, d8 = lane & 7;
            const float mx = fmaxf(l0[k], fmaxf(l1[k], l2[k])); float w0 = __expf(l0[k] - mx), w1 = __expf(l1[k] - mx), w2 = __expf(l2[k] - mx);
            const float rs = 1.f / (w0 + w1 + w2); w0 *= rs; w1 *= rs; w2 *= rs;
            const unsigned aw[4] = {a[k].x, a[k].y, a[k].z, a[k].w}, bw[4] = {bb[k].x, bb[k].y, bb[k].z, bb[k].w}, cw[4] = {cc[k].x, cc[k].y, cc[k].z, cc[k].w}; u32x4v o; unsigned ow[4];
#pragma unroll
            for (int i = 0; i < 4; ++i) ow[i] = pk2(w0 * __uint_as_float(aw[i] << 16) + w1 * __uint_as_float(bw[i] << 16) + w2 * __uint_as_float(cw[i] << 16),
                                                 w0 * __uint_as_float(aw[i] & 0xffff0000u) + w1 * __uint_as_float(bw[i] & 0xffff0000u) + w2 * __uint_as_float(cw[i] & 0xffff0000u));
            o.x = ow[0]; o.y = ow[1]; o.z = ow[2]; o.w = ow[3];
            *(u32x4v*)(Y + (size_t)row * YK + 1024 + hh * 64 + d8 * 8) = o; } }
    }
}
DEV void cache_new_rows(float* out, unsigned char* ws, int l, int G, int c) {
    const int tid = tid_opaque(); const bf16_t* Z = (const bf16_t*)(ws + WS_Z);
    const int gt = c * (NWAVES * 64) + tid, NT_ = G * NWAVES * 64;
#pragma unroll
    for (int g = 0; g < 3; ++g) { const int Wc = g == 0 ? 128 : (g == 1 ? 512 : 2048);
        const size_t o_s = g == 0 ? O_W128S : (g == 1 ? O_W512S : O_W2048S), o_p = g == 0 ? O_W128P : (g == 1 ? O_W512P : O_W2048P);
        const int n_s = 32 * 8 * 128, n_p = Wc * 128;
        for (int i = gt; i < n_s + n_p; i += NT_) { int zrow; float* dst;
            const int e4 = i & 127, e = e4 * 4, kv = e >> 8, hh = (e >> 6) & 3, d = e & 63;
            if (i < n_s) { const int rr = i >> 7, b = rr >> 3, tt = rr & 7; zrow = MP + b * 8 + tt; dst = out + o_s + (((size_t)l * 32 + b) * Wc + (Wc - 8 + tt)) * 512 + e; }
            else { const int ri = (i - n_s) >> 7; zrow = MP - Wc + ri; dst = out + o_p + ((size_t)l * Wc + ri) * 512 + e; }
            const u32x2v z = *(const u32x2v*)(Z + (size_t)zrow * NIN + (kv ? ZC_VC : ZC_KC) + (g * 4 + hh) * 64 + d);
            *(f32x4v*)dst = (f32x4v){__uint_as_float(z.x << 16), __uint_as_float(z.x & 0xffff0000u), __uint_as_float(z.y << 16), __uint_as_float(z.y & 0xffff0000u)}; } }
}
constexpr size_t WS_HU = 900 * MiB;
constexpr size_t WS_HS = 916 * MiB;
constexpr size_t WS_HD = 932 * MiB;
constexpr int HQ_P = 272, HK_P = 80;
constexpr int H_QT = 0, H_KT = 8704, H_KH = 17408, H_VT = 27648, H_DV = 37888, HB_SZ = 38400;
constexpr int H_AT = 2 * HB_SZ, H_CS = H_AT + 2560, H_RS = H_CS + 2048;
template <int MODE  >
DEV void hgrn_item(const float* const* in, float* out, unsigned char* ws, LAS unsigned char* lds, int l, int idx) {
    const int tid = tid_opaque(), lane = tid & 63, w = tid >> 6, fr = lane & 15, fq = lane >> 4;
    const int ch = tid & 127, part = tid >> 7;
    const bf16_t* Z = (const bf16_t*)(ws + WS_Z); bf16_t* Y = (bf16_t*)(ws + WS_Y);
    const int h = idx & 3, blk = idx >> 2;
    const int row_base = MODE == 2 ? MP + blk * 8 : blk * 256;
    constexpr int NCH = MODE == 2 ? 1 : 8;
    float lb = 0.f;
    if (l == 1) { const float r0 = in[21][h * 128 + ch], r1 = in[21][512 + h * 128 + ch]; lb = 1.f / (1.f + __expf(r0 - r1)); }
    const float omlb = 1.f - lb;
    f32x4v S[8];
    if (MODE == 0) {
#pragma unroll
        for (int i = 0; i < 8; ++i) S[i] = (f32x4v){0.f, 0.f, 0.f, 0.f};
    } else if (MODE == 1) { const f32x4v* sp = (const f32x4v*)(ws + WS_HS) + (size_t)idx * 4096;
#pragma unroll
        for (int i = 0; i < 8; ++i) S[i] = sp[(i * 8 + w) * 64 + lane];
    } else { const float* sp = in[4] + (((size_t)l * 32 + blk) * 4 + h) * 16384;
#pragma unroll
        for (int i = 0; i < 8; ++i)
#pragma unroll
            for (int j = 0; j < 4; ++j) S[i][j] = sp[(16 * i + 4 * fq + j) * 128 + 16 * w + fr];
    }
    float dsum = 0.f;
    const float ng = in[22][l * 128 + 16 * w + fr];
    float rq[8], rz[8], rv[8];
    auto load_raw = [&](int cidx) {
#pragma unroll
        for (int k = 0; k < 8; ++k) { const int tok = part * 8 + k;
            if (MODE == 2 && tok >= 8) { rq[k] = 0.f; rz[k] = 0.f; rv[k] = 0.f; }
            else { const bf16_t* z = Z + (size_t)(row_base + cidx * 32 + tok) * NIN + h * 128 + ch;
                rq[k] = MODE == 0 ? 0.f : bf2f(z[ZC_QB]); rz[k] = bf2f(z[ZC_FB]); rv[k] = bf2f(z[ZC_IB]); } }
    };
    float lf[8], kk[8];
    auto prep1 = [&]() {
        float run = 0.f;
#pragma unroll
        for (int k = 0; k < 8; ++k) { const bool pad = MODE == 2 && part * 8 + k >= 8;
            const float sg = __builtin_amdgcn_rcpf(1.f + __expf(-rz[k]));
            const float f = lb + omlb * sg; run += pad ? 0.f : __logf(f); lf[k] = run; kk[k] = pad ? 0.f : omlb * (1.f - sg); }
        ((LAS float*)(lds + H_CS))[part * 128 + ch] = run;
    };
    auto prep2 = [&](LAS unsigned char* hb) {
        float pre = 0.f, tot = 0.f;
#pragma unroll
        for (int p = 0; p < 4; ++p) { const float v = ((const LAS float*)(lds + H_CS))[p * 128 + ch]; tot += v; pre += p < part ? v : 0.f; }
        u32x4v kh, vt; unsigned khw[4], vtw[4];
#pragma unroll
        for (int k2 = 0; k2 < 4; ++k2) {
            float qa, ka, ha, qb, kb2, hb2;
            { const float b = pre + lf[2 * k2]; ha = kk[2 * k2] * __expf(tot - b); if (MODE != 0) { qa = rq[2 * k2] * __expf(b); ka = kk[2 * k2] * __expf(fminf(-b, 80.f)); } }
            { const float b = pre + lf[2 * k2 + 1]; hb2 = kk[2 * k2 + 1] * __expf(tot - b); if (MODE != 0) { qb = rq[2 * k2 + 1] * __expf(b); kb2 = kk[2 * k2 + 1] * __expf(fminf(-b, 80.f)); } }
            const int t0 = part * 8 + 2 * k2;
            if (MODE != 0) {
                *(LAS unsigned short*)(hb + H_QT + t0 * HQ_P + ch * 2) = f2bf(qa); *(LAS unsigned short*)(hb + H_QT + (t0 + 1) * HQ_P + ch * 2) = f2bf(qb);
                *(LAS unsigned short*)(hb + H_KT + t0 * HQ_P + ch * 2) = f2bf(ka); *(LAS unsigned short*)(hb + H_KT + (t0 + 1) * HQ_P + ch * 2) = f2bf(kb2); }
            khw[k2] = pk2(ha, hb2); vtw[k2] = pk2(rv[2 * k2], rv[2 * k2 + 1]); }
        kh.x = khw[0]; kh.y = khw[1]; kh.z = khw[2]; kh.w = khw[3]; vt.x = vtw[0]; vt.y = vtw[1]; vt.z = vtw[2]; vt.w = vtw[3];
        *(LAS u32x4v*)(hb + H_KH + ch * HK_P + part * 16) = kh; *(LAS u32x4v*)(hb + H_VT + ch * HK_P + part * 16) = vt;
        if (part == 0) { ((LAS float*)(hb + H_DV))[ch] = __expf(tot); dsum += tot; }
    };
    load_raw(0);
    prep1();
    __syncthreads();
    prep2(lds);
    if (NCH > 1) load_raw(1);
    __syncthreads();
#pragma unroll 1
    for (int cidx = 0; cidx < NCH; ++cidx) {
        LAS unsigned char* hb = lds + (cidx & 1) * HB_SZ;
        float rg[8];
        if (MODE != 0) {
#pragma unroll
            for (int mb = 0; mb < 2; ++mb)
#pragma unroll
                for (int j = 0; j < 4; ++j) { const int t = mb * 16 + fq * 4 + j;
                    rg[mb * 4 + j] = (MODE == 2 && t >= 8) ? 0.f : bf2f(Z[(size_t)(row_base + cidx * 32 + t) * NIN + ZC_GB + h * 128 + 16 * w + fr]); }
        }
        if (cidx + 1 < NCH) prep1();
        if (MODE != 0 && w < 4) {
            const int mb = w == 0 ? 0 : (w == 3 ? 0 : 1), nbk = w == 2 ? 1 : (w == 3 ? 1 : 0);
            f32x4v a = {0.f, 0.f, 0.f, 0.f};
            if (w < 3) {
#pragma unroll
                for (int ks = 0; ks < 4; ++ks) { const bf16x8v qa = *(const LAS bf16x8v*)(hb + H_QT + (mb * 16 + fr) * HQ_P + ks * 64 + fq * 16);
                    const bf16x8v kb = *(const LAS bf16x8v*)(hb + H_KT + (nbk * 16 + fr) * HQ_P + ks * 64 + fq * 16);
                    a = __builtin_amdgcn_mfma_f32_16x16x32_bf16(qa, kb, a, 0, 0, 0); }
            }
#pragma unroll
            for (int j = 0; j < 4; ++j) { const bool keep = w == 1 || (w != 3 && fr <= fq * 4 + j);
                *(LAS unsigned short*)(lds + H_AT + (mb * 16 + fq * 4 + j) * HK_P + (nbk * 16 + fr) * 2) = f2bf(keep ? a[j] : 0.f); }
        }
        __syncthreads();
        if (cidx + 1 < NCH) { prep2(lds + ((cidx + 1) & 1) * HB_SZ); if (cidx + 2 < NCH) load_raw(cidx + 2); }
        const bf16x8v vfrag = *(const LAS bf16x8v*)(hb + H_VT + (16 * w + fr) * HK_P + fq * 16);
        f32x4v o[2];
        if (MODE != 0) {
            bf16x8v sb[4];
#pragma unroll
            for (int pb = 0; pb < 4; ++pb) { u32x4v t; t.x = pk2(S[2 * pb][0], S[2 * pb][1]); t.y = pk2(S[2 * pb][2], S[2 * pb][3]); t.z = pk2(S[2 * pb + 1][0], S[2 * pb + 1][1]); t.w = pk2(S[2 * pb + 1][2], S[2 * pb + 1][3]);
                sb[pb] = __builtin_bit_cast(bf16x8v, t); }
#pragma unroll
            for (int mb = 0; mb < 2; ++mb) {
                const bf16x8v af = *(const LAS bf16x8v*)(lds + H_AT + (mb * 16 + fr) * HK_P + fq * 16);
                f32x4v a = __builtin_amdgcn_mfma_f32_16x16x32_bf16(af, vfrag, (f32x4v){0.f, 0.f, 0.f, 0.f}, 0, 0, 0);
#pragma unroll
                for (int pb = 0; pb < 4; ++pb) { const LAS unsigned char* qr = hb + H_QT + (mb * 16 + fr) * HQ_P + fq * 8;
                    const u32x2v q0 = *(const LAS u32x2v*)(qr + (2 * pb) * 32), q1 = *(const LAS u32x2v*)(qr + (2 * pb + 1) * 32);
                    u32x4v qa; qa.x = q0.x; qa.y = q0.y; qa.z = q1.x; qa.w = q1.y;
                    a = __builtin_amdgcn_mfma_f32_16x16x32_bf16(__builtin_bit_cast(bf16x8v, qa), sb[pb], a, 0, 0, 0); }
                o[mb] = a; }
        }
#pragma unroll
        for (int i = 0; i < 8; ++i) { const f32x4v dv = *(const LAS f32x4v*)(hb + H_DV + (16 * i + 4 * fq) * 4);
            const bf16x8v kf = *(const LAS bf16x8v*)(hb + H_KH + (16 * i + fr) * HK_P + fq * 16);
            S[i] = __builtin_amdgcn_mfma_f32_16x16x32_bf16(kf, vfrag, S[i] * dv, 0, 0, 0); }
        if (MODE != 0) {
#pragma unroll
            for (int mb = 0; mb < 2; ++mb)
#pragma unroll
                for (int j = 0; j < 4; ++j) { float q = o[mb][j] * o[mb][j];
                    q = row16_sum(q);
                    if (fr == 0) ((LAS float*)(lds + H_RS))[w * 32 + mb * 16 + fq * 4 + j] = q; }
        }
        __syncthreads();
        if (MODE != 0) {
#pragma unroll
            for (int mb = 0; mb < 2; ++mb)
#pragma unroll
                for (int j = 0; j < 4; ++j) { const int t = mb * 16 + fq * 4 + j; float q = 0.f;
#pragma unroll
                    for (int ww = 0; ww < 8; ++ww) q += ((const LAS float*)(lds + H_RS))[ww * 32 + t];
                    const float rinv = rsqrtf(q * (1.f / 128.f) + 1e-6f);
                    if (MODE == 2 && t >= 8) continue;
                    const size_t row = (size_t)(row_base + cidx * 32 + t);
                    Y[row * YK + 512 + h * 128 + 16 * w + fr] = f2bf(o[mb][j] * rinv * ng * rg[mb * 4 + j]); }
        }
    }
    __syncthreads();
    if (MODE == 0) { f32x4v* up = (f32x4v*)(ws + WS_HU) + (size_t)idx * 4096;
#pragma unroll
        for (int i = 0; i < 8; ++i) up[(i * 8 + w) * 64 + lane] = S[i];
        if (part == 0) ((float*)(ws + WS_HD))[(size_t)idx * 128 + ch] = __expf(dsum);
    } else if (MODE == 2) { float* sp = out + O_HGS + (((size_t)l * 32 + blk) * 4 + h) * 16384;
#pragma unroll
        for (int i = 0; i < 8; ++i)
#pragma unroll
            for (int j = 0; j < 4; ++j) sp[(16 * i + 4 * fq + j) * 128 + 16 * w + fr] = S[i][j];
    }
}
DEV void hgrn_scan(float* out, unsigned char* ws, int l, int item) {
    const int tid = tid_opaque(); const int p = item * 512 + tid;
    const int h = p >> 12, q = p & 4095, i = q >> 9, w = (q >> 6) & 7, lane = q & 63, fr = lane & 15, fq = lane >> 4;
    const f32x4v* U = (const f32x4v*)(ws + WS_HU); f32x4v* Sst = (f32x4v*)(ws + WS_HS); const float* D = (const float*)(ws + WS_HD);
    f32x4v s = {0.f, 0.f, 0.f, 0.f};
#pragma unroll 1
    for (int sc0 = 0; sc0 < 64; sc0 += 8) {
        f32x4v u[8], d[8];
#pragma unroll
        for (int k = 0; k < 8; ++k) { const size_t o4 = ((size_t)(sc0 + k) * 4 + h) * 4096 + q; u[k] = U[o4]; d[k] = *(const f32x4v*)(D + ((size_t)(sc0 + k) * 4 + h) * 128 + 16 * i + 4 * fq); }
#pragma unroll
        for (int k = 0; k < 8; ++k) { Sst[((size_t)(sc0 + k) * 4 + h) * 4096 + q] = s; s = s * d[k] + u[k]; }
    }
    float* sp = out + O_HGP + ((size_t)l * 4 + h) * 16384;
#pragma unroll
    for (int j = 0; j < 4; ++j) sp[(16 * i + 4 * fq + j) * 128 + 16 * w + fr] = s[j];
}
#define XB_TMO      128
#define XB_XCNT(j)  (256  + 64 * (j))
#define XB_XSUB(j)  (1280 + 64 * (j))
#define XB_XGEN(j)  (2304 + 64 * (j))
#define XB_TOP      3328
#define XB_TOPGEN   3392
#define XCD_BAR_WORDS 3456
#define XB_SPIN_CAP (1u << 18)

__device__ __forceinline__ unsigned xb_ld(unsigned* p)              { return __hip_atomic_load(p, __ATOMIC_RELAXED, __HIP_MEMORY_SCOPE_AGENT); }
__device__ __forceinline__ unsigned xb_add(unsigned* p, unsigned v) { return __hip_atomic_fetch_add(p, v, __ATOMIC_RELAXED, __HIP_MEMORY_SCOPE_AGENT); }
__device__ __forceinline__ unsigned xb_xcc_id() { return (unsigned)__builtin_amdgcn_s_getreg((3 << 11) | 20) & 0xFu; }
#define XB_SPIN(cond, bar) do { unsigned _sp = 0; while (cond) { __builtin_amdgcn_s_sleep(1); \
    if ((++_sp & 255u) == 0u) { if (xb_ld(&(bar)[XB_TMO])) break; if (_sp > XB_SPIN_CAP) { atomicAdd(&(bar)[XB_TMO], 1u); break; } } } } while (0)

struct XcdBarrier {
    unsigned* bar; unsigned x;
    volatile LAS unsigned* st;
};

__device__ __forceinline__ XcdBarrier xcd_barrier_post(unsigned* bar, volatile LAS unsigned* st) {
    XcdBarrier b; b.bar = bar; b.x = xb_xcc_id(); b.st = st;
    if (threadIdx.x == 0) (void)xb_add(&bar[XB_XCNT(b.x)], 1u);
    return b;
}
__device__ __forceinline__ void xcd_barrier_complete(unsigned* bar, unsigned x, unsigned& nloc, unsigned& nx) {
    const unsigned G = gridDim.x * gridDim.y * gridDim.z;
    unsigned sum, cnt, mine, sp = 0u;
    for (;;) {
        sum = 0u; cnt = 0u; mine = 0u;
#pragma unroll
        for (unsigned j = 0; j < 16; ++j) { const unsigned c = xb_ld(&bar[XB_XCNT(j)]); sum += c; cnt += (c > 0u) ? 1u : 0u; mine = (j == x) ? c : mine; }
        if (sum == G) break;
        __builtin_amdgcn_s_sleep(1);
        if ((++sp & 255u) == 0u) { if (xb_ld(&bar[XB_TMO])) break; if (sp > XB_SPIN_CAP) { atomicAdd(&bar[XB_TMO], 1u); break; } }
    }
    nloc = mine > 0u ? mine : 1u; nx = cnt > 0u ? cnt : 1u;
}

__device__ __forceinline__ void xcd_barrier(const XcdBarrier& b) {
    asm volatile("s_waitcnt vmcnt(0)" ::: "memory");
    __syncthreads();
    if (threadIdx.x == 0) {
        unsigned* bar = b.bar;
        __builtin_amdgcn_s_waitcnt(0);
        unsigned nloc = b.st[0], nx = b.st[1];
        if (nloc == 0u) { xcd_barrier_complete(bar, b.x, nloc, nx); b.st[0] = nloc; b.st[1] = nx; }
        const unsigned old = xb_add(&bar[XB_XSUB(b.x)], 1u);
        const unsigned gen = old / nloc;
        if (old + 1u == (gen + 1u) * nloc) {
            __builtin_amdgcn_fence(__ATOMIC_RELEASE, "agent");
            asm volatile("s_waitcnt vmcnt(0)" ::: "memory");
            const unsigned og = xb_add(&bar[XB_TOP], 1u);
            const unsigned tg = og / nx;
            if (og + 1u == (tg + 1u) * nx) xb_add(&bar[XB_TOPGEN], 1u);
            else XB_SPIN(xb_ld(&bar[XB_TOPGEN]) == tg, bar);
            __builtin_amdgcn_fence(__ATOMIC_ACQUIRE, "agent");
            xb_add(&bar[XB_XGEN(b.x)], 1u);
            asm volatile("s_waitcnt vmcnt(0)" ::: "memory");
        } else {
            XB_SPIN(xb_ld(&bar[XB_XGEN(b.x)]) == gen, bar);
            __builtin_amdgcn_fence(__ATOMIC_ACQUIRE, "agent");
            asm volatile("s_waitcnt vmcnt(0)" ::: "memory");
        }
    }
    __syncthreads();
}
namespace cg = cooperative_groups;
constexpr int LDS_BYTES = 147456, RING_OFF = 0;
constexpr int PH_PRO = 0, PH_LAYER0 = 1, PH_PER_LAYER = 10, PH_END = PH_LAYER0 + 2 * PH_PER_LAYER;
constexpr int P_G1 = 0, P_MIX1 = 1, P_MIX2 = 2, P_MIX3 = 3, P_G2 = 4, P_G3 = 5, P_E1 = 6, P_G4 = 7, P_G5 = 8, P_E2 = 9;
struct Args { const float* in[29]; float* out; unsigned char* ws; int ph_lo, ph_hi; };
static_assert(sizeof(Args) == 31 * 8 + 8, "Args has no padding");

__global__ void __launch_bounds__(NWAVES * 64, 2) mega(Args args) {
    extern __shared__ __attribute__((aligned(16))) unsigned char lds_raw[];
    LAS unsigned char* lds = (LAS unsigned char*)lds_raw;
    cg::grid_group grid = cg::this_grid();
    volatile LAS unsigned* bst = (volatile LAS unsigned*)(lds + LDS_BYTES - 64);
    if (threadIdx.x < 16) bst[threadIdx.x] = 0u;
    __syncthreads();
    const XcdBarrier xbar = xcd_barrier_post((unsigned*)(args.ws + WS_CTL + 4096), bst);
    const int G = gridDim.x, c = blockIdx.x;
    const int lo = args.ph_lo, hi = args.ph_hi;
#pragma unroll 1
    for (int ph = lo; ph < hi; ++ph) {
        unsigned char* ws = args.ws; asm volatile("" : "+s"(ws));
        const int l = ph >= PH_LAYER0 + PH_PER_LAYER ? 1 : 0, k = ph == PH_PRO ? -1 : ph - PH_LAYER0 - l * PH_PER_LAYER;
        bf16_t* XN = (bf16_t*)(ws + WS_XN); bf16_t* Z = (bf16_t*)(ws + WS_Z); bf16_t* Y = (bf16_t*)(ws + WS_Y); bf16_t* MIX = (bf16_t*)(ws + WS_MIX);
        bf16_t* OB = (bf16_t*)(ws + WS_OB); bf16_t* HID = (bf16_t*)(ws + WS_HID); float* X1 = (float*)(ws + WS_X1); float* X2 = (float*)(ws + WS_X2);
        unsigned char* wl = ws + WS_W + (size_t)l * WS_WL;
        if (ph == PH_PRO) {
            phase_prologue(args.in, args.out, ws, lds, G, c);
        }
        else if (k == P_G1) {
            pg8::Gemm g{XN, (const bf16_t*)(wl + W_IN), MT, NIN, DM}; pg8::StaticOrder S; S.init(MT, NIN, G, c, DM);
            pg8::EpiZ E{Z, args.in[13] + (size_t)l * 3072, (bf16_t*)(ws + WS_GF)};
            pg8::gemm_phase<pg8::EpiZ, pg8::StaticOrder, true, true>(lds + RING_OFF, g, S, E);
        } else if (k == P_MIX1) {
            { volatile LAS int* qslot = (volatile LAS int*)(lds + LDS_BYTES - 128); unsigned* qctr = (unsigned*)(ws + WS_CTL) + 64 * (1 + l);
                int it = c;
                for (;;) {
                    if (it >= 1440) break;
                    if (it < 256) lru_item<false>(args.in, args.out, ws, lds, l, false, it);
                    else if (it < 288) lru_item<true>(args.in, args.out, ws, lds, l, true, it - 256);
                    else if (it < 544) hgrn_item<0>(args.in, args.out, ws, lds, l, it - 288);
                    else if (it < 672) hgrn_item<2>(args.in, args.out, ws, lds, l, it - 544);
                    else attn_prompt_item(ws, lds, it - 672);
                    if (threadIdx.x == 0) qslot[0] = G + (int)__hip_atomic_fetch_add(qctr, 1u, __ATOMIC_RELAXED, __HIP_MEMORY_SCOPE_AGENT);
                    __syncthreads(); it = qslot[0]; __syncthreads();
                } }
        } else if (k == P_MIX2) {
            if (c < 32) hgrn_scan(args.out, ws, l, c); else if (c == 32) lru_scan(args.out, ws, l);
            else {
                const int c2 = c - 33, G2 = G - 33;
                { const int tid = tid_opaque(), lane = tid & 63, gw = c2 * NWAVES + (tid >> 6); for (int it = gw; it < 1536; it += G2 * NWAVES) attn_sample_item(args.in, ws, l, it, lane); }
                cache_new_rows(args.out, ws, l, G2, c2);
                attn_merge(ws, G2, c2, 0, MP * 4 / 8);
            }
        } else if (k == P_MIX3) {
            for (int it = c; it < 256; it += G) lru_item<true>(args.in, args.out, ws, lds, l, false, it);
            for (int it = c; it < 256; it += G) hgrn_item<1>(args.in, args.out, ws, lds, l, it);
            attn_merge_sample(ws, G, c);
        } else if (k == P_G2) {
            pg8::Gemm g{Y, (const bf16_t*)(wl + W_BR), MT, DM, YK}; pg8::SplitOrder S; S.init(MP, DM, G, c, YK, 4, 5);
            pg8::EpiMix E{(const bf16_t*)(ws + WS_GF), MIX, (float*)(ws + WS_PSM)};
            pg8::gemm_phase<pg8::EpiMix, pg8::SplitOrder, true, true>(lds + RING_OFF, g, S, E);
        } else if (k == P_G3) {
            pg8::Gemm g{MIX, (const bf16_t*)(wl + W_OUT), MT, DM, DM}; pg8::SplitOrder S; S.init(MP, DM, G, c, DM, 4, 4);
            S.fin = pg8::Finisher{(const float*)(ws + WS_PSM), 5, MIX + (size_t)MP * DM, DM, 0};
            pg8::EpiBf<0> E{OB, DM, (float*)(ws + WS_OS3)};
            pg8::gemm_phase<pg8::EpiBf<0>, pg8::SplitOrder, true, true>(lds + RING_OFF, g, S, E);
        } else if (k == P_E1) {
            phase_elt(l == 0 ? args.in[0] : X2, l == 0 ? args.in[1] : X2 + (size_t)MP * DM, OB, (const float*)(ws + WS_OS3), 4, args.in[9] + (size_t)l * DM, X1, XN, G, c);
        } else if (k == P_G4) {
            pg8::Gemm g{XN, (const bf16_t*)(wl + W_UP), MT, DFF, DM}; pg8::SplitOrder S; S.init(MP, DFF, G, c, DM, 16, 4);
            pg8::EpiBf<1> E{HID, DFF, (float*)(ws + WS_PSH)};
            pg8::gemm_phase<pg8::EpiBf<1>, pg8::SplitOrder, true, true>(lds + RING_OFF, g, S, E);
        } else if (k == P_G5) {
            pg8::Gemm g{HID, (const bf16_t*)(wl + W_DN), MT, DM, DFF}; pg8::SplitOrder S; S.init(MP, DM, G, c, DFF, 4, 16);
            S.fin = pg8::Finisher{(const float*)(ws + WS_PSH), 4, HID + (size_t)MP * DFF, DFF, 1};
            pg8::EpiBf<0> E{OB, DM, (float*)(ws + WS_OS5)};
            pg8::gemm_phase<pg8::EpiBf<0>, pg8::SplitOrder, true, true>(lds + RING_OFF, g, S, E);
        } else if (k == P_E2) {
            phase_elt(X1, X1 + (size_t)MP * DM, OB, (const float*)(ws + WS_OS5), 16, args.in[11] + (size_t)l * DM, l == 0 ? X2 : args.out, l == 0 ? XN : nullptr, G, c);
        }
        if (ph + 1 < hi) { if (lo < 0) grid.sync(); else xcd_barrier(xbar); }
    }
}
extern "C" void kernel_launch(void* const* d_in, const int* in_sizes, int n_in, void* d_out, int out_size, void* d_ws, size_t ws_size, hipStream_t stream) {
    static int grid = 0;
    if (grid == 0) {
        int dev = 0, cus = 0, per_cu = 0;
        (void)hipGetDevice(&dev); (void)hipDeviceGetAttribute(&cus, hipDeviceAttributeMultiprocessorCount, dev);
        (void)hipFuncSetAttribute((const void*)mega, hipFuncAttributeMaxDynamicSharedMemorySize, LDS_BYTES);
        (void)hipOccupancyMaxActiveBlocksPerMultiprocessor(&per_cu, (const void*)mega, NWAVES * 64, LDS_BYTES);
        if (per_cu < 1) per_cu = 1;
        grid = cus;
        (void)hipGetLastError();
    }
    Args a{};
    for (int i = 0; i < 29; ++i) a.in[i] = (const float*)d_in[i];
    a.out = (float*)d_out; a.ws = (unsigned char*)d_ws; a.ph_lo = 0; a.ph_hi = PH_END;
    (void)hipMemsetAsync((unsigned char*)d_ws + WS_CTL, 0, 65536, stream);
    void* kargs[] = {&a};
    (void)hipLaunchCooperativeKernel((const void*)mega, dim3(grid), dim3(NWAVES * 64), kargs, LDS_BYTES, stream);
}
```

Before: 2.309 ms.

## Overlap split-K finish with GEMM, bf16 residuals, batched loads, and tile permutation

Several unrelated changes land together. Split-K partial finishing for the sample rows moves out of the next GEMM's a_ready into spare workgroups, which poll a published atomic counter at the end of the producing GEMM. Residual streams X1/X2 are stored as bf16 instead of fp32 to cut traffic. Gate loads in the epilogues and partial-sum loads are batched ahead of use with sched_barriers to raise memory-level parallelism. The G1 tile order is permuted, the MIX2 scans and attention work are folded into attn_merge to overlap, and the prologue uses all waves. Storing residuals in bf16 loses precision, and the spin-waiting adds a risk of stalls.

```diff
diff --git a/kernel.hip b/kernel.hip
--- a/kernel.hip
+++ b/kernel.hip
@@ -53,21 +53,23 @@
 struct Gemm { const bf16_t* A; const bf16_t* Bt; int M, N, K; };
 
 struct StaticOrder {
-    int nM, nN, nwg, G, c, ntK;
+    int nM, nN, nwg, G, c, ntK; bool perm31 = false;
     __host__ __device__ void init(int M, int N, int G_, int c_, int K_ = 0) { nM = M / BM; nN = N / BM; nwg = nM * nN; G = G_; c = c_; ntK = K_ / BK; }
     __host__ __device__ bool next(int i, Unit& u) const {
         const long L = (long)i * G + c; if (L >= nwg) return false;
         int wgid = (int)L; { const int q = nwg / NXCD, r = nwg % NXCD, xcd = wgid % NXCD, off = wgid / NXCD; wgid = (xcd < r ? xcd * (q + 1) : r * (q + 1) + (xcd - r) * q) + off; }
         const int nig = WGM * nN, gid = wgid / nig, fm = gid * WGM, gsz = (nM - fm) < WGM ? (nM - fm) : WGM;
-        u.pm = fm + ((wgid % nig) % gsz); u.pn = (wgid % nig) / gsz; u.k0 = 0; u.nt = ntK; u.split = 0; return true;
+        u.pm = fm + ((wgid % nig) % gsz); u.pn = (wgid % nig) / gsz; u.k0 = 0; u.nt = ntK; u.split = 0;
+        if (perm31) { const int p = u.pn, s = 5 * (p % 12); const unsigned long long t0 = 0x1d05349544384c0ull, t1 = 0x5da55c361bd3d0eull, t2 = 0x7b3d8f2ecull; u.pn = (int)(((p < 12 ? t0 : (p < 24 ? t1 : t2)) >> s) & 31ull); }
+        return true;
     }
     __device__ __forceinline__ void a_ready(const Unit&) const {}
     __device__ __forceinline__ void done(const Unit&) const {}
 };
 struct Finisher { const float* part; int nks; bf16_t* dst; int ld; int act; };
 struct SplitOrder {
-    StaticOrder P; int npieces, npn, c; Finisher fin;
-    __host__ __device__ void init(int Mp, int N, int G_, int c_, int K_, int npn_, int nsplit_) { P.init(Mp, N, G_, c_, K_); c = c_; npn = npn_; npieces = npn_ * nsplit_; fin.part = nullptr; }
+    StaticOrder P; int npieces, npn, c; Finisher fin; unsigned* pub;
+    __host__ __device__ void init(int Mp, int N, int G_, int c_, int K_, int npn_, int nsplit_) { P.init(Mp, N, G_, c_, K_); c = c_; npn = npn_; npieces = npn_ * nsplit_; fin.part = nullptr; pub = nullptr; }
     __host__ __device__ bool next(int i, Unit& u) const {
         if (c < npieces) { if (i == 0) { u.pm = P.nM; u.pn = c % npn; u.k0 = (c / npn) * 4; u.nt = 4; u.split = 1; return true; } return P.next(i - 1, u); }
         return P.next(i, u);
@@ -76,23 +78,38 @@
         if (fin.part == nullptr || !u.split) return;
         int tid = threadIdx.x; asm volatile("" : "+v"(tid));
         const int colb = u.k0 * BK;
-#pragma unroll 4
-        for (int i = 0; i < 32; ++i) { const int idx4 = i * 512 + tid, row = idx4 >> 6, c4 = idx4 & 63;
-            const float* p = fin.part + (size_t)row * fin.ld + colb + c4 * 4; f32x4 s = *(const f32x4*)p;
-            for (int ks = 1; ks < fin.nks; ++ks) s = s + *(const f32x4*)(p + (size_t)ks * 256 * fin.ld);
-            if (fin.act == 1) {
-#pragma unroll
-                for (int j = 0; j < 4; ++j) { const float a = fmaxf(s[j], 0.f); s[j] = a * a; } }
-            unsigned w0 = cvt_pk_bf16(s[0], s[1]), w1 = cvt_pk_bf16(s[2], s[3]);
-            unsigned long long w = (unsigned long long)w0 | ((unsigned long long)w1 << 32);
-            *(unsigned long long*)(fin.dst + (size_t)row * fin.ld + colb + c4 * 4) = w; }
+        const int nks = fin.nks;
+#pragma unroll 1
+        for (int i0 = 0; i0 < 32; i0 += 4) { f32x4 v[4][5];
+#pragma unroll
+            for (int ii = 0; ii < 4; ++ii) { const int idx4 = (i0 + ii) * 512 + tid, row = idx4 >> 6, c4 = idx4 & 63;
+                const float* p = fin.part + (size_t)row * fin.ld + colb + c4 * 4;
+#pragma unroll
+                for (int ks = 0; ks < 5; ++ks) v[ii][ks] = *(const f32x4*)(p + (size_t)(ks < nks ? ks : nks - 1) * 256 * fin.ld); }
+            __builtin_amdgcn_sched_barrier(0);
+#pragma unroll
+            for (int ii = 0; ii < 4; ++ii) { const int idx4 = (i0 + ii) * 512 + tid, row = idx4 >> 6, c4 = idx4 & 63;
+                f32x4 s = (v[ii][0] + v[ii][1]) + (v[ii][2] + v[ii][3]);
+                if (nks > 4) s = s + v[ii][4];
+                if (fin.act == 1) {
+#pragma unroll
+                    for (int j = 0; j < 4; ++j) { const float a = fmaxf(s[j], 0.f); s[j] = a * a; } }
+                unsigned w0 = cvt_pk_bf16(s[0], s[1]), w1 = cvt_pk_bf16(s[2], s[3]);
+                unsigned long long w = (unsigned long long)w0 | ((unsigned long long)w1 << 32);
+                *(unsigned long long*)(fin.dst + (size_t)row * fin.ld + colb + c4 * 4) = w; }
+            __builtin_amdgcn_sched_barrier(0); }
         asm volatile("s_waitcnt vmcnt(0)" ::: "memory");
         __syncthreads();
         __builtin_amdgcn_fence(__ATOMIC_ACQUIRE, "agent");
         asm volatile("s_waitcnt vmcnt(0)" ::: "memory");
         __syncthreads();
     }
-    __device__ __forceinline__ void done(const Unit&) const {}
+    __device__ __forceinline__ void done(const Unit& u) const {
+        if (pub == nullptr || !u.split) return;
+        asm volatile("s_waitcnt vmcnt(0)" ::: "memory");
+        __builtin_amdgcn_s_barrier();
+        if (threadIdx.x == 0) { __builtin_amdgcn_fence(__ATOMIC_RELEASE, "agent"); __hip_atomic_fetch_add(pub, 1u, __ATOMIC_RELAXED, __HIP_MEMORY_SCOPE_AGENT); }
+    }
 };
 __device__ __forceinline__ float fsig(float x) { return __builtin_amdgcn_rcpf(1.f + __expf(-x)); }
 __device__ __forceinline__ float bflo(unsigned w) { return __uint_as_float(w << 16); }
@@ -172,16 +189,22 @@
         int tidl = (wr * 4 + wc) * 64 + fq * 16 + fr; asm volatile("" : "+v"(tidl));
         const char* ga_p = (const char*)GF + ((size_t)(((seg * 4 + u.pn) * 65 + u.pm) * 16) * 512 + tidl) * 8; const char* gb_p = ga_p + (size_t)4 * 65 * 16 * 512 * 8;
 #pragma unroll
-        for (int ai = 0; ai < 2; ++ai)
-#pragma unroll
-            for (int m = 0; m < 4; ++m) {
-#pragma unroll
-                for (int bj = 0; bj < 2; ++bj) { const u32x2 ga = *(const u32x2*)(ga_p + (ai * 8 + m * 2 + bj) * 4096), gb = *(const u32x2*)(gb_p + (ai * 8 + m * 2 + bj) * 4096);
-                    f32x4 r0, r1;
-#pragma unroll
-                    for (int k = 0; k < 4; ++k) { r0[k] = gq(ga.x, k) * __builtin_amdgcn_rcpf(gq(gb.x, k)); r1[k] = gq(ga.y, k) * __builtin_amdgcn_rcpf(gq(gb.y, k)); }
+        for (int ai = 0; ai < 2; ++ai) {
+            u32x2 ga[4][2], gb[4][2];
+#pragma unroll
+            for (int m = 0; m < 4; ++m)
+#pragma unroll
+                for (int bj = 0; bj < 2; ++bj) { ga[m][bj] = *(const u32x2*)(ga_p + (ai * 8 + m * 2 + bj) * 4096); gb[m][bj] = *(const u32x2*)(gb_p + (ai * 8 + m * 2 + bj) * 4096); }
+            __builtin_amdgcn_sched_barrier(0);
+#pragma unroll
+            for (int m = 0; m < 4; ++m)
+#pragma unroll
+                for (int bj = 0; bj < 2; ++bj) { f32x4 r0, r1;
+#pragma unroll
+                    for (int k = 0; k < 4; ++k) { r0[k] = gq(ga[m][bj].x, k) * __builtin_amdgcn_rcpf(gq(gb[m][bj].x, k)); r1[k] = gq(ga[m][bj].y, k) * __builtin_amdgcn_rcpf(gq(gb[m][bj].y, k)); }
                     acc[ai][bj][m][0] = acc[ai][bj][m][0] * r0; acc[ai][bj][m][1] = acc[ai][bj][m][1] * r1; }
-                if (m == 3) asm volatile("" ::: "memory"); }
+            __builtin_amdgcn_sched_barrier(0);
+        }
     }
     __device__ __forceinline__ void operator()(const f32x4 (&acc)[2][2][4][2], const Unit& u, int wr, int wc, int fr, int fq) const {
         int row0 = u.pm * BM + wr * 64 + fr; const int col0 = u.pn * BM + wc * 32 + 8 * fq;
@@ -190,13 +213,21 @@
         if (u.split) {
             const int br = u.k0 >= 16 ? 2 : (u.k0 >= 8 ? 1 : 0);
             float* ps = PS + (size_t)(u.k0 >> 2) * (256 * 1024);
+            u32x2 gs[2][4][2];
+#pragma unroll
+            for (int ai = 0; ai < 2; ++ai)
+#pragma unroll
+                for (int m = 0; m < 4; ++m)
+#pragma unroll
+                    for (int bj = 0; bj < 2; ++bj) gs[ai][m][bj] = *(const u32x2*)((const char*)GF + ((size_t)(((br * 4 + u.pn) * 65 + u.pm) * 16 + ai * 8 + m * 2 + bj) * 512 + tidl) * 8);
+            __builtin_amdgcn_sched_barrier(0);
 #pragma unroll
             for (int ai = 0; ai < 2; ++ai)
 #pragma unroll
                 for (int m = 0; m < 4; ++m) { const int row = row0 + ai * HALF + m * 16;
                     float* rowp = (float*)((char*)ps + (unsigned)(((row - u.pm * BM) * 1024 + col0) * 4));
 #pragma unroll
-                    for (int bj = 0; bj < 2; ++bj) { const u32x2 g = *(const u32x2*)((const char*)GF + ((size_t)(((br * 4 + u.pn) * 65 + u.pm) * 16 + ai * 8 + m * 2 + bj) * 512 + tidl) * 8);
+                    for (int bj = 0; bj < 2; ++bj) { const u32x2 g = gs[ai][m][bj];
                         f32x4 v0 = acc[ai][bj][m][0], v1 = acc[ai][bj][m][1];
 #pragma unroll
                         for (int k = 0; k < 4; ++k) { v0[k] *= gq(g.x, k) * (1.f / 255.f); v1[k] *= gq(g.y, k) * (1.f / 255.f); }
@@ -204,12 +235,20 @@
                     asm volatile("" ::: "memory"); }
             return;
         }
+        u32x2 gs[2][4][2];
 #pragma unroll
         for (int ai = 0; ai < 2; ++ai)
 #pragma unroll
+            for (int m = 0; m < 4; ++m)
+#pragma unroll
+                for (int bj = 0; bj < 2; ++bj) gs[ai][m][bj] = *(const u32x2*)((const char*)GF + ((size_t)(((8 + u.pn) * 65 + u.pm) * 16 + ai * 8 + m * 2 + bj) * 512 + tidl) * 8);
+        __builtin_amdgcn_sched_barrier(0);
+#pragma unroll
+        for (int ai = 0; ai < 2; ++ai)
+#pragma unroll
             for (int m = 0; m < 4; ++m) { const int row = row0 + ai * HALF + m * 16; bf16_t* rowp = (bf16_t*)((char*)O + (unsigned)((row * 1024 + col0) * 2));
 #pragma unroll
-                for (int bj = 0; bj < 2; ++bj) { const u32x2 g = *(const u32x2*)((const char*)GF + ((size_t)(((8 + u.pn) * 65 + u.pm) * 16 + ai * 8 + m * 2 + bj) * 512 + tidl) * 8);
+                for (int bj = 0; bj < 2; ++bj) { const u32x2 g = gs[ai][m][bj];
                     f32x4 v0 = acc[ai][bj][m][0], v1 = acc[ai][bj][m][1];
 #pragma unroll
                     for (int k = 0; k < 4; ++k) { v0[k] *= gq(g.x, k) * (1.f / 255.f); v1[k] *= gq(g.y, k) * (1.f / 255.f); }
@@ -344,6 +383,7 @@
 constexpr int NWAVES = 8;
 constexpr size_t WS_LAGG = 870 * MiB;
 constexpr size_t WS_LHIN = 871 * MiB;
+constexpr size_t WS_LAB = 991 * MiB;
 constexpr size_t WS_LRUW = 872 * MiB;
 typedef float f32x4v __attribute__((ext_vector_type(4)));
 typedef unsigned u32x4v __attribute__((ext_vector_type(4)));
@@ -387,20 +427,48 @@
     for (int j = 0; j < 4; ++j) { u32x2v w; w.x = pk2(v[j].x * rinv, v[j].y * rinv); w.y = pk2(v[j].z * rinv, v[j].w * rinv); o8[64 * j] = w; }
 }
 struct EltRow { u32x2v o[4]; f32x4v x[4]; };
-DEV void elt_load(EltRow& r, const float* __restrict__ x, const bf16_t* __restrict__ O, int lane) {
-    const u32x2v* orow = (const u32x2v*)O + lane; const f32x4v* xr = (const f32x4v*)x + lane;
-#pragma unroll
-    for (int j = 0; j < 4; ++j) { r.o[j] = __builtin_nontemporal_load(orow + 64 * j); r.x[j] = __builtin_nontemporal_load(xr + 64 * j); }
-}
-DEV void elt_load_f32(EltRow& r, f32x4v (&of)[4], const float* __restrict__ x, const float* __restrict__ O, int nks, int lane) {
-    const f32x4v* orow = (const f32x4v*)O + lane; const f32x4v* xr = (const f32x4v*)x + lane;
-#pragma unroll
-    for (int j = 0; j < 4; ++j) { of[j] = orow[64 * j]; r.x[j] = xr[64 * j]; }
-    for (int ks = 1; ks < nks; ++ks) { orow += 65536;
-#pragma unroll
-        for (int j = 0; j < 4; ++j) of[j] += orow[64 * j]; }
-}
-DEV void elt_finish(const f32x4v (&o)[4], const f32x4v (&x)[4], const f32x4v (&gv)[4], float* __restrict__ xout, bf16_t* __restrict__ xn, int lane) {
+DEV f32x4v bf4(u32x2v w) { return (f32x4v){__uint_as_float(w.x << 16), __uint_as_float(w.x & 0xffff0000u), __uint_as_float(w.y << 16), __uint_as_float(w.y & 0xffff0000u)}; }
+DEV void elt_load(EltRow& r, const float* __restrict__ x, const bf16_t* __restrict__ xb, const bf16_t* __restrict__ O, int lane) {
+    const u32x2v* orow = (const u32x2v*)O + lane;
+#pragma unroll
+    for (int j = 0; j < 4; ++j) r.o[j] = __builtin_nontemporal_load(orow + 64 * j);
+    if (xb) { const u32x2v* xr = (const u32x2v*)xb + lane;
+#pragma unroll
+        for (int j = 0; j < 4; ++j) r.x[j] = bf4(__builtin_nontemporal_load(xr + 64 * j)); }
+    else { const f32x4v* xr = (const f32x4v*)x + lane;
+#pragma unroll
+        for (int j = 0; j < 4; ++j) r.x[j] = __builtin_nontemporal_load(xr + 64 * j); }
+}
+DEV void elt_load_f32(EltRow& r, f32x4v (&of)[4], const float* __restrict__ x, const bf16_t* __restrict__ xb, const float* __restrict__ O, int nks, int lane) {
+    const f32x4v* orow = (const f32x4v*)O + lane;
+#pragma unroll
+    for (int j = 0; j < 4; ++j) of[j] = orow[64 * j];
+    if (xb) { const u32x2v* xr = (const u32x2v*)xb + lane;
+#pragma unroll
+        for (int j = 0; j < 4; ++j) r.x[j] = bf4(xr[64 * j]); }
+    else { const f32x4v* xr = (const f32x4v*)x + lane;
+#pragma unroll
+        for (int j = 0; j < 4; ++j) r.x[j] = xr[64 * j]; }
+    { orow += 65536; f32x4v t[4];
+#pragma unroll
+      for (int j = 0; j < 4; ++j) t[j] = orow[64 * j];
+      __builtin_amdgcn_sched_barrier(0);
+#pragma unroll
+      for (int j = 0; j < 4; ++j) of[j] += t[j];
+      __builtin_amdgcn_sched_barrier(0); }
+#pragma unroll 1
+    for (int ks = 2; ks < nks; ks += 2) { f32x4v t[2][4];
+#pragma unroll
+        for (int u = 0; u < 2; ++u)
+#pragma unroll
+            for (int j = 0; j < 4; ++j) t[u][j] = orow[(size_t)(u + 1) * 65536 + 64 * j];
+        orow += 2 * 65536;
+        __builtin_amdgcn_sched_barrier(0);
+#pragma unroll
+        for (int j = 0; j < 4; ++j) of[j] += t[0][j] + t[1][j];
+        __builtin_amdgcn_sched_barrier(0); }
+}
+DEV void elt_finish(const f32x4v (&o)[4], const f32x4v (&x)[4], const f32x4v (&gv)[4], float* __restrict__ xout, bf16_t* __restrict__ xob, bf16_t* __restrict__ xn, int lane) {
     float s = 0.f;
 #pragma unroll
     for (int j = 0; j < 4; ++j) s += (o[j].x * o[j].x + o[j].y * o[j].y) + (o[j].z * o[j].z + o[j].w * o[j].w);
@@ -417,17 +485,52 @@
     const float rinv2 = rsqrtf(wave_sum(s2) * (1.f / DM) + 1e-6f);
     u32x2v* o8 = (u32x2v*)xn + lane;
 #pragma unroll
-    for (int j = 0; j < 4; ++j) { __builtin_nontemporal_store(v[j], xo + 64 * j); u32x2v w; w.x = pk2(v[j].x * rinv2, v[j].y * rinv2); w.y = pk2(v[j].z * rinv2, v[j].w * rinv2); o8[64 * j] = w; }
+    for (int j = 0; j < 4; ++j) { if (xob) { u32x2v wx; wx.x = pk2(v[j].x, v[j].y); wx.y = pk2(v[j].z, v[j].w); __builtin_nontemporal_store(wx, (u32x2v*)xob + lane + 64 * j); } else __builtin_nontemporal_store(v[j], xo + 64 * j);
+        u32x2v w; w.x = pk2(v[j].x * rinv2, v[j].y * rinv2); w.y = pk2(v[j].z * rinv2, v[j].w * rinv2); o8[64 * j] = w; }
 }
 constexpr size_t WS_OS3 = 933 * MiB, WS_OS5 = 937 * MiB;
 constexpr size_t WS_PSM = 966 * MiB, WS_PSH = 972 * MiB;
 constexpr size_t WS_GF = 735 * MiB;
 constexpr size_t WS_CTL = 0;
+DEV void sample_finish(unsigned* ctr, unsigned need, const float* part, int nks, bf16_t* dst, int ld, int act, int s) {
+    const int tid = tid_opaque();
+    if (tid == 0) { while (__hip_atomic_load(ctr, __ATOMIC_RELAXED, __HIP_MEMORY_SCOPE_AGENT) < need) __builtin_amdgcn_s_sleep(2); }
+    __syncthreads();
+    __builtin_amdgcn_fence(__ATOMIC_ACQUIRE, "agent");
+    asm volatile("s_waitcnt vmcnt(0)" ::: "memory");
+    const int q = ld >> 2, ngrp = (256 * q) >> 16;
+#pragma unroll 1
+    for (int g0 = 0; g0 < ngrp; g0 += 2) { f32x4v v[2][5];
+#pragma unroll
+        for (int gg = 0; gg < 2; ++gg) { const int g = g0 + gg < ngrp ? g0 + gg : ngrp - 1; const int idx4 = (s * ngrp + g) * 512 + tid, row = idx4 / q, c4 = idx4 - row * q;
+            const float* p = part + (size_t)row * ld + c4 * 4;
+#pragma unroll
+            for (int ks = 0; ks < 5; ++ks) v[gg][ks] = *(const f32x4v*)(p + (size_t)(ks < nks ? ks : nks - 1) * 256 * ld); }
+        __builtin_amdgcn_sched_barrier(0);
+#pragma unroll
+        for (int gg = 0; gg < 2; ++gg) { if (g0 + gg < ngrp) { const int idx4 = (s * ngrp + g0 + gg) * 512 + tid, row = idx4 / q, c4 = idx4 - row * q;
+            f32x4v sm = (v[gg][0] + v[gg][1]) + (v[gg][2] + v[gg][3]);
+            if (nks > 4) sm = sm + v[gg][4];
+            if (act == 1) { sm.x = fmaxf(sm.x, 0.f); sm.x *= sm.x; sm.y = fmaxf(sm.y, 0.f); sm.y *= sm.y; sm.z = fmaxf(sm.z, 0.f); sm.z *= sm.z; sm.w = fmaxf(sm.w, 0.f); sm.w *= sm.w; }
+            u32x2v w; w.x = pk2(sm.x, sm.y); w.y = pk2(sm.z, sm.w);
+            *(u32x2v*)(dst + (size_t)row * ld + c4 * 4) = w; } }
+        __builtin_amdgcn_sched_barrier(0); }
+}
 DEV void phase_prologue(const float* const* in, float* out, unsigned char* ws, LAS unsigned char* lds, int G, int c) {
     const int tid = tid_opaque(), lane = tid & 63, wave = tid >> 6;
-    if (wave < 4) {
-        const int gw = c * 4 + wave, NGW = G * 4;
+    {
+        const int gw = c * NWAVES + wave, NGW = G * NWAVES;
         LAS float* scr = (LAS float*)(lds + wave * 16896);
+        bf16_t* XN = (bf16_t*)(ws + WS_XN);
+        for (int m = gw; m < MT; m += 2 * NGW) {
+            const int m1 = m + NGW; const float* x0 = m < MP ? in[0] + (size_t)m * DM : in[1] + (size_t)(m - MP) * DM;
+            const float* x1 = m1 < MP ? in[0] + (size_t)m1 * DM : in[1] + (size_t)(m1 - MP) * DM;
+            f32x4v a0[4], a1[4];
+#pragma unroll
+            for (int j = 0; j < 4; ++j) { a0[j] = ((const f32x4v*)x0)[lane + 64 * j]; if (m1 < MT) a1[j] = ((const f32x4v*)x1)[lane + 64 * j]; }
+            xn_finish(a0, XN + (size_t)m * DM, lane);
+            if (m1 < MT) xn_finish(a1, XN + (size_t)m1 * DM, lane);
+        }
         constexpr int I_IN = 16 * 124, I_BA = 8 * 16, I_BC = 4 * 16, I_OUT = 16 * 16, I_UP = 16 * 64, I_DN = 64 * 16, I_L = I_IN + 2 * I_BA + I_BC + I_OUT + I_UP + I_DN;
         for (int it = gw; it < 2 * I_L; it += NGW) {
             const int l = it / I_L; int r = it % I_L; unsigned char* wl = ws + WS_W + (size_t)l * WS_WL;
@@ -439,65 +542,59 @@
             if (r < I_UP) { wt_item(in[27] + (size_t)l * DM * DFF, DFF, (bf16_t*)(wl + W_UP), DM, 0, in[10] + l * DM, scr, r, lane); continue; } r -= I_UP;
             wt_item(in[28] + (size_t)l * DFF * DM, DM, (bf16_t*)(wl + W_DN), DFF, 0, nullptr, scr, r, lane);
         }
-        bf16_t* XN = (bf16_t*)(ws + WS_XN);
-        for (int m = gw; m < MT; m += 2 * NGW) {
-            const int m1 = m + NGW; const float* x0 = m < MP ? in[0] + (size_t)m * DM : in[1] + (size_t)(m - MP) * DM;
-            const float* x1 = m1 < MP ? in[0] + (size_t)m1 * DM : in[1] + (size_t)(m1 - MP) * DM;
-            f32x4v a0[4], a1[4];
-#pragma unroll
-            for (int j = 0; j < 4; ++j) { a0[j] = ((const f32x4v*)x0)[lane + 64 * j]; if (m1 < MT) a1[j] = ((const f32x4v*)x1)[lane + 64 * j]; }
-            xn_finish(a0, XN + (size_t)m * DM, lane);
-            if (m1 < MT) xn_finish(a1, XN + (size_t)m1 * DM, lane);
-        }
         { bf16_t* lw = (bf16_t*)(ws + WS_LRUW);
-          for (int i = c * 256 + tid; i < 2 * 2 * 8 * 4096; i += G * 256) { const int d = i & 63, e = (i >> 6) & 63, n = (i >> 12) & 7, k = (i >> 15) & 1, l = i >> 16;
+          for (int i = c * 512 + tid; i < 2 * 2 * 8 * 4096; i += G * 512) { const int d = i & 63, e = (i >> 6) & 63, n = (i >> 12) & 7, k = (i >> 15) & 1, l = i >> 16;
               lw[i] = f2bf(in[k ? 18 : 16][((size_t)(l * 8 + n) * 64 + d) * 64 + e]); } }
     }
     unsigned* qctr = (unsigned*)(ws + WS_CTL);
     for (;;) {
         unsigned q = 0; if (lane == 0) q = __hip_atomic_fetch_add(qctr, 1u, __ATOMIC_RELAXED, __HIP_MEMORY_SCOPE_AGENT);
         q = (unsigned)__builtin_amdgcn_readfirstlane((int)q);
-        if (q >= 5376u) break;
-        const int g = q < 256u ? 0 : (q < 1280u ? 1 : 2); const unsigned ql = q - (g == 0 ? 0u : (g == 1 ? 256u : 1280u));
-        const unsigned blk4 = g == 0 ? 16384u : (g == 1 ? 65536u : 262144u), lim4 = blk4 - 1024u;
-        const f32x4v* src = (const f32x4v*)in[5 + g] + 1024 + (size_t)ql * 4096; f32x4v* dst = (f32x4v*)(out + (g == 0 ? O_W128S : (g == 1 ? O_W512S : O_W2048S))) + (size_t)ql * 4096;
-        const unsigned inblk = (ql * 4096u) & (blk4 - 1u);
+        if (q >= 2048u) break;
+        const unsigned blk = q >> 5, m0 = (q & 31u) * 4u;
+        const f32x4v* src = (const f32x4v*)in[7] + (size_t)blk * 262144 + (size_t)(16u * m0 + 8u) * 128; f32x4v* dst = (f32x4v*)(out + O_W2048S) + (size_t)blk * 262144 + (size_t)(16u * m0) * 128;
 #pragma unroll 1
-        for (int it8 = 0; it8 < 8; ++it8) { f32x4v v[8];
-#pragma unroll
-            for (int k = 0; k < 8; ++k) { const unsigned j = (unsigned)(it8 * 8 + k) * 64u + lane; if (inblk + j < lim4) v[k] = __builtin_nontemporal_load(src + j); }
-#pragma unroll
-            for (int k = 0; k < 8; ++k) { const unsigned j = (unsigned)(it8 * 8 + k) * 64u + lane; if (inblk + j < lim4) __builtin_nontemporal_store(v[k], dst + j); } }
-    }
-}
-DEV void phase_elt(const float* xp, const float* xs, const bf16_t* O, const float* OS, int nks, const float* g, float* xout, bf16_t* XN, int G, int c) {
+        for (int it8 = 0; it8 < 4; ++it8) { f32x4v v[16]; const unsigned o = (unsigned)it8 * 2048u + lane;
+#pragma unroll
+            for (int k = 0; k < 16; ++k) v[k] = __builtin_nontemporal_load(src + o + k * 64);
+#pragma unroll
+            for (int k = 0; k < 16; ++k) __builtin_nontemporal_store(v[k], dst + o + k * 64); }
+    }
+}
+#ifndef ELT_STEP
+#define ELT_STEP 1
+#endif
+DEV void phase_elt(const float* xp, const float* xs, const bf16_t* xb  , const bf16_t* O, const float* OS, int nks, const float* g,
+                   float* xout  , bf16_t* xob  , bf16_t* XN, int G, int c) {
     const int tid = tid_opaque(), lane = tid & 63, wave = tid >> 6, gw = c * NWAVES + wave, NGW = G * NWAVES;
     f32x4v gv[4];
 #pragma unroll
     for (int j = 0; j < 4; ++j) gv[j] = ((const f32x4v*)g)[lane + 64 * j];
     EltRow r0, r1;
-    int m = gw;
-    if (m < MP) elt_load(r0, xp + (size_t)m * DM, O + (size_t)m * DM, lane);
+    const bool xmap = (G == 256);
+    int m = xmap ? 2048 * (c & 7) + (ELT_STEP == 1 ? ((c >> 3) * NWAVES + wave) * 8 : (ELT_STEP == 8 ? (c >> 3) * 64 + wave : (c >> 3) * NWAVES + wave)) : gw;
+    const int mstep = xmap ? ELT_STEP : NGW, mend = xmap ? (ELT_STEP == 1 ? m + 8 : (ELT_STEP == 8 ? 2048 * (c & 7) + (c >> 3) * 64 + 64 : 2048 * (c & 7) + 2048)) : MP;
+    if (m < mend) elt_load(r0, xp + (size_t)m * DM, xb ? xb + (size_t)m * DM : nullptr, O + (size_t)m * DM, lane);
 #pragma unroll 1
-    for (; m < MP; m += 2 * NGW) {
-        const int m1 = m + NGW, m2 = m + 2 * NGW;
-        if (m1 < MP) elt_load(r1, xp + (size_t)m1 * DM, O + (size_t)m1 * DM, lane);
+    for (; m < mend; m += 2 * mstep) {
+        const int m1 = m + mstep, m2 = m + 2 * mstep;
+        if (m1 < mend) elt_load(r1, xp + (size_t)m1 * DM, xb ? xb + (size_t)m1 * DM : nullptr, O + (size_t)m1 * DM, lane);
         { f32x4v o[4];
 #pragma unroll
           for (int j = 0; j < 4; ++j) { o[j].x = __uint_as_float(r0.o[j].x << 16); o[j].y = __uint_as_float(r0.o[j].x & 0xffff0000u); o[j].z = __uint_as_float(r0.o[j].y << 16); o[j].w = __uint_as_float(r0.o[j].y & 0xffff0000u); }
-          elt_finish(o, r0.x, gv, xout + (size_t)m * DM, XN ? XN + (size_t)m * DM : nullptr, lane); }
-        if (m2 < MP) elt_load(r0, xp + (size_t)m2 * DM, O + (size_t)m2 * DM, lane);
-        if (m1 < MP) { f32x4v o[4];
+          elt_finish(o, r0.x, gv, xout + (size_t)m * DM, xob ? xob + (size_t)m * DM : nullptr, XN ? XN + (size_t)m * DM : nullptr, lane); }
+        if (m2 < mend) elt_load(r0, xp + (size_t)m2 * DM, xb ? xb + (size_t)m2 * DM : nullptr, O + (size_t)m2 * DM, lane);
+        if (m1 < mend) { f32x4v o[4];
 #pragma unroll
           for (int j = 0; j < 4; ++j) { o[j].x = __uint_as_float(r1.o[j].x << 16); o[j].y = __uint_as_float(r1.o[j].x & 0xffff0000u); o[j].z = __uint_as_float(r1.o[j].y << 16); o[j].w = __uint_as_float(r1.o[j].y & 0xffff0000u); }
-          elt_finish(o, r1.x, gv, xout + (size_t)m1 * DM, XN ? XN + (size_t)m1 * DM : nullptr, lane); }
+          elt_finish(o, r1.x, gv, xout + (size_t)m1 * DM, xob ? xob + (size_t)m1 * DM : nullptr, XN ? XN + (size_t)m1 * DM : nullptr, lane); }
     }
     for (int ms = gw; ms < MS; ms += NGW) { const int mm = MP + ms; f32x4v o[4];
-        if (OS) { elt_load_f32(r0, o, xs + (size_t)ms * DM, OS + (size_t)ms * DM, nks, lane); }
-        else { elt_load(r0, xs + (size_t)ms * DM, O + (size_t)mm * DM, lane);
+        if (OS) { elt_load_f32(r0, o, xs + (size_t)ms * DM, xb ? xb + (size_t)mm * DM : nullptr, OS + (size_t)ms * DM, nks, lane); }
+        else { elt_load(r0, xs + (size_t)ms * DM, xb ? xb + (size_t)mm * DM : nullptr, O + (size_t)mm * DM, lane);
 #pragma unroll
           for (int j = 0; j < 4; ++j) { o[j].x = __uint_as_float(r0.o[j].x << 16); o[j].y = __uint_as_float(r0.o[j].x & 0xffff0000u); o[j].z = __uint_as_float(r0.o[j].y << 16); o[j].w = __uint_as_float(r0.o[j].y & 0xffff0000u); } }
-        elt_finish(o, r0.x, gv, xout + (size_t)mm * DM, XN ? XN + (size_t)mm * DM : nullptr, lane); }
+        elt_finish(o, r0.x, gv, xout + (size_t)mm * DM, xob ? xob + (size_t)mm * DM : nullptr, XN ? XN + (size_t)mm * DM : nullptr, lane); }
 }
 
 constexpr int XC_P = 516;
@@ -513,20 +610,27 @@
       float u0, u1, u2;
       if (sample) { const float* st = in[2] + ((size_t)l * 32 + idx) * 3 * 512; u0 = st[c]; u1 = st[512 + c]; u2 = st[1024 + c]; }
       else if (idx == 0) { u0 = 0.f; u1 = 0.f; u2 = 0.f; }
-      else { u0 = bf2f(Z[(size_t)(row0 - 3) * NIN + c]); u1 = bf2f(Z[(size_t)(row0 - 2) * NIN + c]); u2 = bf2f(Z[(size_t)(row0 - 1) * NIN + c]); }
-      if (!sample) { bf16_t ur[64];
+      else { u0 = 0.f; u1 = 0.f; u2 = 0.f; }
+      if (!sample) { bf16_t ur[64], up[3];
+#pragma unroll
+          for (int t = 0; t < 3; ++t) up[t] = Z[(size_t)(idx > 0 ? row0 - 3 + t : t) * NIN + c];
 #pragma unroll
           for (int t = 0; t < 64; ++t) ur[t] = Z[(size_t)(row0 + t) * NIN + c];
+          __builtin_amdgcn_sched_barrier(0);
+          if (idx > 0) { u0 = bf2f(up[0]); u1 = bf2f(up[1]); u2 = bf2f(up[2]); }
 #pragma unroll
           for (int t = 0; t < 64; ++t) { const float u3 = bf2f(ur[t]); xc[t * XC_P + c] = cb + w0 * u0 + w1 * u1 + w2 * u2 + w3 * u3; u0 = u1; u1 = u2; u2 = u3; }
       } else {
-#pragma unroll
-          for (int t = 0; t < 8; ++t) { const float u3 = bf2f(Z[(size_t)(row0 + t) * NIN + c]); xc[t * XC_P + c] = cb + w0 * u0 + w1 * u1 + w2 * u2 + w3 * u3; u0 = u1; u1 = u2; u2 = u3; }
+          bf16_t ur8[8];
+#pragma unroll
+          for (int t = 0; t < 8; ++t) ur8[t] = Z[(size_t)(row0 + t) * NIN + c];
+          __builtin_amdgcn_sched_barrier(0);
+#pragma unroll
+          for (int t = 0; t < 8; ++t) { const float u3 = bf2f(ur8[t]); xc[t * XC_P + c] = cb + w0 * u0 + w1 * u1 + w2 * u2 + w3 * u3; u0 = u1; u1 = u2; u2 = u3; }
       }
-      if (FINAL) {
-          if (sample) { float* o = out + O_CONVS + ((size_t)l * 32 + idx) * 3 * 512; o[c] = u0; o[512 + c] = u1; o[1024 + c] = u2; }
-          else if (idx == 255) { float* o = out + O_CONVP + (size_t)l * 3 * 512; o[c] = u0; o[512 + c] = u1; o[1024 + c] = u2; }
-      } }
+      if (FINAL && sample) { float* o = out + O_CONVS + ((size_t)l * 32 + idx) * 3 * 512; o[c] = u0; o[512 + c] = u1; o[1024 + c] = u2; }
+      else if (!FINAL && !sample && idx == 255) { float* o = out + O_CONVP + (size_t)l * 3 * 512; o[c] = u0; o[512 + c] = u1; o[1024 + c] = u2; }
+    }
     bf16x8l bw[2][4][2];
     { const bf16_t* wb = (const bf16_t*)(ws + WS_LRUW) + ((size_t)(l * 2) * 8 + w) * 4096 + fr * 64 + fq * 8;
 #pragma unroll
@@ -555,7 +659,7 @@
 #pragma unroll
             for (int ks = 0; ks < 2; ++ks) { rp = __builtin_amdgcn_mfma_f32_16x16x32_bf16(af[ks], bw[0][nt][ks], rp, 0, 0, 0); ip = __builtin_amdgcn_mfma_f32_16x16x32_bf16(af[ks], bw[1][nt][ks], ip, 0, 0, 0); }
             const int cc = w * 64 + nt * 16 + fr;
-            float aj[4], bj[4];
+            float aj[4], bj[4], lgj[4];
 #pragma unroll
             for (int j = 0; j < 4; ++j) { const int t = mt * 16 + fq * 4 + j;
                 const float x = xc[t * XC_P + cc];
@@ -564,7 +668,10 @@
                 const float em = x2 > -0.25f ? -x2 * (1.f + x2 * (0.5f + x2 * (0.16666667f + x2 * (0.041666668f + x2 * (0.0083333333f + x2 * 0.0013888889f))))) : 1.f - a * a;
                 const float mult = (!sample && idx == 0 && t == 0) ? 1.f : __builtin_sqrtf(em);
                 const bool valid = t < T;
-                aj[j] = valid ? a : 1.f; bj[j] = valid ? mult * ig * x : 0.f; }
+                aj[j] = valid ? a : 1.f; bj[j] = valid ? mult * ig * x : 0.f; lgj[j] = log_a; }
+            if (!FINAL) {
+#pragma unroll
+                for (int j = 0; j < 4; ++j) ((unsigned*)(ws + WS_LAB))[(size_t)(row0 + mt * 16 + fq * 4 + j) * 512 + cc] = pk2(lgj[j], bj[j]); }
             float A4 = aj[0] * aj[1] * aj[2] * aj[3], B4 = ((bj[0] * aj[1] + bj[1]) * aj[2] + bj[2]) * aj[3] + bj[3];
             { const float A1 = __shfl(A4, (lane - 16) & 63), B1 = __shfl(B4, (lane - 16) & 63); if (fq >= 1) { B4 = B1 * A4 + B4; A4 = A1 * A4; } }
             { const float A2 = __shfl(A4, (lane - 32) & 63), B2 = __shfl(B4, (lane - 32) & 63); if (fq >= 2) { B4 = B2 * A4 + B4; A4 = A2 * A4; } }
@@ -585,6 +692,16 @@
 #pragma unroll
         for (int nt = 0; nt < 4; ++nt) { ag[w * 64 + nt * 16 + fr] = Ac[nt]; ag[512 + w * 64 + nt * 16 + fr] = Hc[nt]; } }
     __syncthreads();
+}
+DEV void lru_final_item(unsigned char* ws, int idx) {
+    const int c = tid_opaque(); const unsigned* lab = (const unsigned*)(ws + WS_LAB) + (size_t)idx * 64 * 512 + c; bf16_t* Y = (bf16_t*)(ws + WS_Y) + (size_t)idx * 64 * YK + c;
+    float h = ((const float*)(ws + WS_LHIN))[(size_t)idx * 512 + c];
+    unsigned w[64];
+#pragma unroll
+    for (int t = 0; t < 64; ++t) w[t] = lab[(size_t)t * 512];
+    __builtin_amdgcn_sched_barrier(0);
+#pragma unroll
+    for (int t = 0; t < 64; ++t) { h = __expf(__uint_as_float(w[t] << 16)) * h + __uint_as_float(w[t] & 0xffff0000u); Y[(size_t)t * YK] = f2bf(h); }
 }
 DEV void lru_scan(float* out, unsigned char* ws, int l) {
     const int c = tid_opaque(); const float* ag = (const float*)(ws + WS_LAGG); float* hin = (float*)(ws + WS_LHIN);
@@ -677,33 +794,53 @@
 }
 
 constexpr size_t WS_OGS = 989 * MiB, WS_LSES = 990 * MiB;
-DEV void attn_sample_item(const float* const* in, unsigned char* ws, int l, int it, int lane) {
+DEV void attn_sample_item(const float* const* in, float* out, unsigned char* ws, int l, int it, int lane) {
     const bf16_t* Z = (const bf16_t*)(ws + WS_Z);
     const int half = it & 1, i1 = it >> 1, g = i1 % 3, rs = i1 / 3, b = rs >> 3, t = rs & 7;
     const int dil = g == 0 ? 1 : (g == 1 ? 4 : 16), Wc = 128 * dil;
     const float* cache = in[5 + g] + ((size_t)l * 32 + b) * Wc * 512;
+    const bool wr_tok = g == 0 ? t == 0 : (g == 1 ? t < 4 : true);
+    float* outc = out + (g == 0 ? O_W128S : (g == 1 ? O_W512S : O_W2048S)) + ((size_t)l * 32 + b) * Wc * 512;
     const int hh = lane >> 4, dq = lane & 15, hd = g * 4 + hh;
     f32x4v q4;
     { const u32x2v w = *(const u32x2v*)(Z + (size_t)(MP + rs) * NIN + ZC_QC + hd * 64 + dq * 4);
       q4 = (f32x4v){__uint_as_float(w.x << 16), __uint_as_float(w.x & 0xffff0000u), __uint_as_float(w.y << 16), __uint_as_float(w.y & 0xffff0000u)}; }
     float m = -1e30f, lsum = 0.f; f32x4v acc = {0.f, 0.f, 0.f, 0.f};
-    const int j0 = half ? 65 : 0, nj = half ? 64 : 65;
+    const int j0 = half ? 65 : 0, jend = half ? 129 : 65;
+    auto reduce8 = [&](const f32x4v (&k4)[8], const f32x4v (&v4)[8], int nv) {
+        float s[8]; float bm = m;
+#pragma unroll
+        for (int u = 0; u < 8; ++u) { float d = q4.x * k4[u].x + q4.y * k4[u].y + q4.z * k4[u].z + q4.w * k4[u].w; d = row16_sum(d);
+            s[u] = (u < nv) ? d : -1e30f; bm = fmaxf(bm, s[u]); }
+        const float corr = __expf(m - bm); lsum *= corr; acc = acc * corr; m = bm;
+#pragma unroll
+        for (int u = 0; u < 8; ++u) { const float p = s[u] > -1e29f ? __expf(s[u] - bm) : 0.f; lsum += p; acc += v4[u] * p; } };
+    int jc = j0;
+    if (half == 0) {
+        const int jn = t / dil + 1;
+        u32x2v kw[8], vw[8];
+#pragma unroll
+        for (int u = 0; u < 8; ++u) { const int ju = u < jn ? u : jn - 1; const bf16_t* zp = Z + (size_t)(MP + b * 8 + t - dil * ju) * NIN + hd * 64 + dq * 4;
+            kw[u] = *(const u32x2v*)(zp + ZC_KC); vw[u] = *(const u32x2v*)(zp + ZC_VC); }
+        __builtin_amdgcn_sched_barrier(0);
+        f32x4v k4[8], v4[8];
+#pragma unroll
+        for (int u = 0; u < 8; ++u) { k4[u] = (f32x4v){__uint_as_float(kw[u].x << 16), __uint_as_float(kw[u].x & 0xffff0000u), __uint_as_float(kw[u].y << 16), __uint_as_float(kw[u].y & 0xffff0000u)};
+            v4[u] = (f32x4v){__uint_as_float(vw[u].x << 16), __uint_as_float(vw[u].x & 0xffff0000u), __uint_as_float(vw[u].y << 16), __uint_as_float(vw[u].y & 0xffff0000u)}; }
+        reduce8(k4, v4, jn);
+        jc = jn;
+    }
 #pragma unroll 1
-    for (int jb = 0; jb < nj; jb += 8) {
+    for (int jb = jc; jb < jend; jb += 8) {
         f32x4v k4[8], v4[8];
 #pragma unroll
-        for (int u = 0; u < 8; ++u) { const int j = j0 + jb + u; const int jj = j < j0 + nj ? j : j0 + nj - 1; const int idx = dil * (128 - jj) + t;
-            if (idx < Wc) { const float* rp = cache + (size_t)idx * 512 + hh * 64 + dq * 4; k4[u] = *(const f32x4v*)rp; v4[u] = *(const f32x4v*)(rp + 256); }
-            else { const bf16_t* zp = Z + (size_t)(MP + b * 8 + idx - Wc) * NIN + hd * 64 + dq * 4; const u32x2v kw = *(const u32x2v*)(zp + ZC_KC), vw = *(const u32x2v*)(zp + ZC_VC);
-                k4[u] = (f32x4v){__uint_as_float(kw.x << 16), __uint_as_float(kw.x & 0xffff0000u), __uint_as_float(kw.y << 16), __uint_as_float(kw.y & 0xffff0000u)};
-                v4[u] = (f32x4v){__uint_as_float(vw.x << 16), __uint_as_float(vw.x & 0xffff0000u), __uint_as_float(vw.y << 16), __uint_as_float(vw.y & 0xffff0000u)}; } }
-        float s[8]; float bm = m;
-#pragma unroll
-        for (int u = 0; u < 8; ++u) { float d = q4.x * k4[u].x + q4.y * k4[u].y + q4.z * k4[u].z + q4.w * k4[u].w; d = row16_sum(d);
-            s[u] = (jb + u < nj) ? d : -1e30f; bm = fmaxf(bm, s[u]); }
-        const float corr = __expf(m - bm); lsum *= corr; acc = acc * corr; m = bm;
-#pragma unroll
-        for (int u = 0; u < 8; ++u) { const float p = s[u] > -1e29f ? __expf(s[u] - bm) : 0.f; lsum += p; acc += v4[u] * p; }
+        for (int u = 0; u < 8; ++u) { const int j = jb + u, jj = j < jend ? j : jend - 1, idx = dil * (128 - jj) + t;
+            const float* rp = cache + (size_t)idx * 512 + hh * 64 + dq * 4; k4[u] = *(const f32x4v*)rp; v4[u] = *(const f32x4v*)(rp + 256); }
+        reduce8(k4, v4, jend - jb);
+        if (wr_tok) {
+#pragma unroll
+            for (int u = 0; u < 8; ++u) { const int idx = dil * (128 - (jb + u)) + t;
+                if (jb + u < jend && idx >= 8) { float* op = outc + (size_t)(idx - 8) * 512 + hh * 64 + dq * 4; __builtin_nontemporal_store(k4[u], (f32x4v*)op); __builtin_nontemporal_store(v4[u], (f32x4v*)(op + 256)); } } }
     }
     const float rl = 1.f / lsum;
     { u32x2v wv; wv.x = pk2(acc.x * rl, acc.y * rl); wv.y = pk2(acc.z * rl, acc.w * rl);
@@ -713,30 +850,37 @@
 DEV void attn_merge_sample(unsigned char* ws, int G, int c) {
     const int tid = tid_opaque(); const bf16_t* og = (const bf16_t*)(ws + WS_OGS); const float* lse = (const float*)(ws + WS_LSES); bf16_t* Y = (bf16_t*)(ws + WS_Y);
     for (int i = c * (NWAVES * 64) + tid; i < 256 * 4 * 8; i += G * NWAVES * 64) { const int d8 = i & 7, hh = (i >> 3) & 3, rs = i >> 5;
-        float lv[6], mx = -1e30f;
-#pragma unroll
-        for (int p = 0; p < 6; ++p) { lv[p] = lse[((size_t)p * 256 + rs) * 4 + hh]; mx = fmaxf(mx, lv[p]); }
+        float lv[6], mx = -1e30f; u32x4v av[6];
+#pragma unroll
+        for (int p = 0; p < 6; ++p) { lv[p] = lse[((size_t)p * 256 + rs) * 4 + hh]; av[p] = *(const u32x4v*)(og + ((size_t)p * 256 + rs) * 256 + hh * 64 + d8 * 8); }
+        __builtin_amdgcn_sched_barrier(0);
+#pragma unroll
+        for (int p = 0; p < 6; ++p) mx = fmaxf(mx, lv[p]);
         float o[8], wsum = 0.f;
 #pragma unroll
         for (int k = 0; k < 8; ++k) o[k] = 0.f;
 #pragma unroll
         for (int p = 0; p < 6; ++p) { const float w = __expf(lv[p] - mx); wsum += w;
-            const u32x4v a = *(const u32x4v*)(og + ((size_t)p * 256 + rs) * 256 + hh * 64 + d8 * 8); const unsigned aw[4] = {a.x, a.y, a.z, a.w};
+            const unsigned aw[4] = {av[p].x, av[p].y, av[p].z, av[p].w};
 #pragma unroll
             for (int k = 0; k < 4; ++k) { o[2 * k] += w * __uint_as_float(aw[k] << 16); o[2 * k + 1] += w * __uint_as_float(aw[k] & 0xffff0000u); } }
         const float rw = 1.f / wsum; u32x4v ov; ov.x = pk2(o[0] * rw, o[1] * rw); ov.y = pk2(o[2] * rw, o[3] * rw); ov.z = pk2(o[4] * rw, o[5] * rw); ov.w = pk2(o[6] * rw, o[7] * rw);
         *(u32x4v*)(Y + (size_t)(MP + rs) * YK + 1024 + hh * 64 + d8 * 8) = ov; }
 }
-DEV void attn_merge(unsigned char* ws, int G, int c, int wi_lo, int wi_hi) {
+template <class F>
+DEV void attn_merge(unsigned char* ws, int G, int c, int wi_lo, int wi_hi, F mid) {
     const int tid = tid_opaque(), lane = tid & 63, wave = tid >> 6, gw = c * NWAVES + wave, NGW = G * NWAVES;
     const bf16_t* og = (const bf16_t*)(ws + WS_OG); const float* lse = (const float*)(ws + WS_LSE); bf16_t* Y = (bf16_t*)(ws + WS_Y);
+    bool mid_done = false;
     for (int wi0 = wi_lo + gw; wi0 < wi_hi; wi0 += 4 * NGW) {
         float l0[4], l1[4], l2[4]; u32x4v a[4], bb[4], cc[4];
 #pragma unroll
-        for (int k = 0; k < 4; ++k) { const int wi = wi0 + k * NGW; if (wi < wi_hi) { const int pr = wi * 8 + (lane >> 3), row = pr >> 2, hh = pr & 3, d8 = lane & 7;
+        for (int k = 0; k < 4; ++k) { const int wi_ = wi0 + k * NGW, wi = wi_ < wi_hi ? wi_ : wi_hi - 1; {
+            const int pr = wi * 8 + (lane >> 3), row = pr >> 2, hh = pr & 3, d8 = lane & 7;
             l0[k] = lse[(size_t)row * 4 + hh]; l1[k] = lse[((size_t)MT + row) * 4 + hh]; l2[k] = lse[((size_t)2 * MT + row) * 4 + hh];
             const size_t off = (size_t)row * 256 + hh * 64 + d8 * 8;
             a[k] = *(const u32x4v*)(og + off); bb[k] = *(const u32x4v*)(og + (size_t)MT * 256 + off); cc[k] = *(const u32x4v*)(og + (size_t)2 * MT * 256 + off); } }
+        if (!mid_done) { mid(); mid_done = true; }
 #pragma unroll
         for (int k = 0; k < 4; ++k) { const int wi = wi0 + k * NGW; if (wi < wi_hi) { const int pr = wi * 8 + (lane >> 3), row = pr >> 2, hh = pr & 3, d8 = lane & 7;
             const float mx = fmaxf(l0[k], fmaxf(l1[k], l2[k])); float w0 = __expf(l0[k] - mx), w1 = __expf(l1[k] - mx), w2 = __expf(l2[k] - mx);
@@ -748,6 +892,7 @@
             o.x = ow[0]; o.y = ow[1]; o.z = ow[2]; o.w = ow[3];
             *(u32x4v*)(Y + (size_t)row * YK + 1024 + hh * 64 + d8 * 8) = o; } }
     }
+    if (!mid_done) mid();
 }
 DEV void cache_new_rows(float* out, unsigned char* ws, int l, int G, int c) {
     const int tid = tid_opaque(); const bf16_t* Z = (const bf16_t*)(ws + WS_Z);
@@ -831,7 +976,17 @@
         *(LAS u32x4v*)(hb + H_KH + ch * HK_P + part * 16) = kh; *(LAS u32x4v*)(hb + H_VT + ch * HK_P + part * 16) = vt;
         if (part == 0) { ((LAS float*)(hb + H_DV))[ch] = __expf(tot); dsum += tot; }
     };
-    load_raw(0);
+    {
+      bf16_t tq[8], tz[8], tv[8];
+#pragma unroll
+      for (int k = 0; k < 8; ++k) { const int tok = part * 8 + k, tk = MODE == 2 ? (tok & 7) : tok;
+          const bf16_t* z = Z + (size_t)(row_base + tk) * NIN + h * 128 + ch;
+          tq[k] = MODE == 0 ? (bf16_t)0 : z[ZC_QB]; tz[k] = z[ZC_FB]; tv[k] = z[ZC_IB]; }
+      __builtin_amdgcn_sched_barrier(0);
+#pragma unroll
+      for (int k = 0; k < 8; ++k) { const bool pad = MODE == 2 && part * 8 + k >= 8;
+          rq[k] = (MODE == 0 || pad) ? 0.f : bf2f(tq[k]); rz[k] = pad ? 0.f : bf2f(tz[k]); rv[k] = pad ? 0.f : bf2f(tv[k]); }
+      __builtin_amdgcn_sched_barrier(0); }
     prep1();
     __syncthreads();
     prep2(lds);
@@ -1023,7 +1178,8 @@
     const int lo = args.ph_lo, hi = args.ph_hi;
 #pragma unroll 1
     for (int ph = lo; ph < hi; ++ph) {
-        unsigned char* ws = args.ws; asm volatile("" : "+s"(ws));
+        unsigned long long zoff = 0ull; asm volatile("" : "+s"(zoff));
+        unsigned char* ws = args.ws + zoff;
         const int l = ph >= PH_LAYER0 + PH_PER_LAYER ? 1 : 0, k = ph == PH_PRO ? -1 : ph - PH_LAYER0 - l * PH_PER_LAYER;
         bf16_t* XN = (bf16_t*)(ws + WS_XN); bf16_t* Z = (bf16_t*)(ws + WS_Z); bf16_t* Y = (bf16_t*)(ws + WS_Y); bf16_t* MIX = (bf16_t*)(ws + WS_MIX);
         bf16_t* OB = (bf16_t*)(ws + WS_OB); bf16_t* HID = (bf16_t*)(ws + WS_HID); float* X1 = (float*)(ws + WS_X1); float* X2 = (float*)(ws + WS_X2);
@@ -1032,7 +1188,7 @@
             phase_prologue(args.in, args.out, ws, lds, G, c);
         }
         else if (k == P_G1) {
-            pg8::Gemm g{XN, (const bf16_t*)(wl + W_IN), MT, NIN, DM}; pg8::StaticOrder S; S.init(MT, NIN, G, c, DM);
+            pg8::Gemm g{XN, (const bf16_t*)(wl + W_IN), MT, NIN, DM}; pg8::StaticOrder S; S.init(MT, NIN, G, c, DM); S.perm31 = true;
             pg8::EpiZ E{Z, args.in[13] + (size_t)l * 3072, (bf16_t*)(ws + WS_GF)};
             pg8::gemm_phase<pg8::EpiZ, pg8::StaticOrder, true, true>(lds + RING_OFF, g, S, E);
         } else if (k == P_MIX1) {
@@ -1049,39 +1205,37 @@
                     __syncthreads(); it = qslot[0]; __syncthreads();
                 } }
         } else if (k == P_MIX2) {
-            if (c < 32) hgrn_scan(args.out, ws, l, c); else if (c == 32) lru_scan(args.out, ws, l);
-            else {
-                const int c2 = c - 33, G2 = G - 33;
-                { const int tid = tid_opaque(), lane = tid & 63, gw = c2 * NWAVES + (tid >> 6); for (int it = gw; it < 1536; it += G2 * NWAVES) attn_sample_item(args.in, ws, l, it, lane); }
-                cache_new_rows(args.out, ws, l, G2, c2);
-                attn_merge(ws, G2, c2, 0, MP * 4 / 8);
-            }
+            attn_merge(ws, G, c, 0, MP * 4 / 8, [&]() {
+                if (c < 32) hgrn_scan(args.out, ws, l, c); else if (c == 32) lru_scan(args.out, ws, l);
+                else { const int c2 = c - 33, G2 = G - 33;
+                    { const int tid = tid_opaque(), lane = tid & 63, gw = c2 * NWAVES + (tid >> 6); for (int it = gw; it < 1536; it += G2 * NWAVES) attn_sample_item(args.in, args.out, ws, l, it, lane); }
+                    cache_new_rows(args.out, ws, l, G2, c2); } });
         } else if (k == P_MIX3) {
-            for (int it = c; it < 256; it += G) lru_item<true>(args.in, args.out, ws, lds, l, false, it);
+            for (int it = c; it < 256; it += G) lru_final_item(ws, it);
             for (int it = c; it < 256; it += G) hgrn_item<1>(args.in, args.out, ws, lds, l, it);
             attn_merge_sample(ws, G, c);
         } else if (k == P_G2) {
-            pg8::Gemm g{Y, (const bf16_t*)(wl + W_BR), MT, DM, YK}; pg8::SplitOrder S; S.init(MP, DM, G, c, YK, 4, 5);
+            pg8::Gemm g{Y, (const bf16_t*)(wl + W_BR), MT, DM, YK}; pg8::SplitOrder S; S.init(MP, DM, G, c, YK, 4, 5); S.pub = (unsigned*)(ws + WS_CTL) + 40 + l * 2;
             pg8::EpiMix E{(const bf16_t*)(ws + WS_GF), MIX, (float*)(ws + WS_PSM)};
             pg8::gemm_phase<pg8::EpiMix, pg8::SplitOrder, true, true>(lds + RING_OFF, g, S, E);
+            if (c >= 128) sample_finish((unsigned*)(args.ws + WS_CTL) + 40 + l * 2, 20u, (const float*)(args.ws + WS_PSM), 5, (bf16_t*)(args.ws + WS_MIX) + (size_t)MP * DM, DM, 0, c - 128);
         } else if (k == P_G3) {
             pg8::Gemm g{MIX, (const bf16_t*)(wl + W_OUT), MT, DM, DM}; pg8::SplitOrder S; S.init(MP, DM, G, c, DM, 4, 4);
-            S.fin = pg8::Finisher{(const float*)(ws + WS_PSM), 5, MIX + (size_t)MP * DM, DM, 0};
             pg8::EpiBf<0> E{OB, DM, (float*)(ws + WS_OS3)};
             pg8::gemm_phase<pg8::EpiBf<0>, pg8::SplitOrder, true, true>(lds + RING_OFF, g, S, E);
         } else if (k == P_E1) {
-            phase_elt(l == 0 ? args.in[0] : X2, l == 0 ? args.in[1] : X2 + (size_t)MP * DM, OB, (const float*)(ws + WS_OS3), 4, args.in[9] + (size_t)l * DM, X1, XN, G, c);
+            phase_elt(args.in[0], args.in[1], l == 0 ? nullptr : (const bf16_t*)X2, OB, (const float*)(ws + WS_OS3), 4, args.in[9] + (size_t)l * DM, nullptr, (bf16_t*)X1, XN, G, c);
         } else if (k == P_G4) {
-            pg8::Gemm g{XN, (const bf16_t*)(wl + W_UP), MT, DFF, DM}; pg8::SplitOrder S; S.init(MP, DFF, G, c, DM, 16, 4);
+            pg8::Gemm g{XN, (const bf16_t*)(wl + W_UP), MT, DFF, DM}; pg8::SplitOrder S; S.init(MP, DFF, G, c, DM, 16, 4); S.pub = (unsigned*)(ws + WS_CTL) + 41 + l * 2;
             pg8::EpiBf<1> E{HID, DFF, (float*)(ws + WS_PSH)};
             pg8::gemm_phase<pg8::EpiBf<1>, pg8::SplitOrder, true, true>(lds + RING_OFF, g, S, E);
+            if (c >= 128) sample_finish((unsigned*)(args.ws + WS_CTL) + 41 + l * 2, 64u, (const float*)(args.ws + WS_PSH), 4, (bf16_t*)(args.ws + WS_HID) + (size_t)MP * DFF, DFF, 1, c - 128);
         } else if (k == P_G5) {
             pg8::Gemm g{HID, (const bf16_t*)(wl + W_DN), MT, DM, DFF}; pg8::SplitOrder S; S.init(MP, DM, G, c, DFF, 4, 16);
-            S.fin = pg8::Finisher{(const float*)(ws + WS_PSH), 4, HID + (size_t)MP * DFF, DFF, 1};
             pg8::EpiBf<0> E{OB, DM, (float*)(ws + WS_OS5)};
             pg8::gemm_phase<pg8::EpiBf<0>, pg8::SplitOrder, true, true>(lds + RING_OFF, g, S, E);
         } else if (k == P_E2) {
-            phase_elt(X1, X1 + (size_t)MP * DM, OB, (const float*)(ws + WS_OS5), 16, args.in[11] + (size_t)l * DM, l == 0 ? X2 : args.out, l == 0 ? XN : nullptr, G, c);
+            phase_elt(nullptr, nullptr, (const bf16_t*)X1, OB, (const float*)(ws + WS_OS5), 16, args.in[11] + (size_t)l * DM, l == 0 ? nullptr : args.out, l == 0 ? (bf16_t*)X2 : nullptr, l == 0 ? XN : nullptr, G, c);
         }
         if (ph + 1 < hi) { if (lo < 0) grid.sync(); else xcd_barrier(xbar); }
     }
```

After: 1.908 ms. 1.21x faster.
